# Kernel optimization log

Hardware: AMD Instinct MI355X
Metric: run time of the kernel (lower is better)

Reference implementation:

```python
"""One inference step (prompt group + sample group) of a 4-layer conditioned hybrid decoder trunk.

Each layer: adaLN-modulated RMSNorm -> ONE combined input projection whose columns are split into
  [pool-mixer input (W_A) | q (W_B) | k (KV_W) | v (KV_W) | S5 input (W_C) | 3 branch gates (3*D_MODEL)],
three parallel causal token mixers on that shared projection
  A: multi-scale trailing-mean pooling (windows 2/4/8/16 on 4 channel groups), pool(x)-x, per-group linear, per-channel scale
  B: sliding-window (128) grouped-query attention with per-head sinks, partial rotary (first quarter of head dims)
  C: S5-style complex-diagonal SSM, 32 MIMO groups of 16 channels -> 64 complex states each, ZOH, associative scan, GELU + GLU
each branch projected to D_MODEL, merged by per-channel sigmoid gates, ONE output projection, gated residual add;
then adaLN-modulated RMSNorm -> SwiGLU FFN -> gated residual add. Final RMSNorm.

Inputs: x_prompt (BATCH, SEQ, D_MODEL), x_sample (DEC_BATCH, DEC_SEQ, D_MODEL),
  cache_win_k / cache_win_v (DEPTH, DEC_BATCH, WIN_BUF, KV_HEADS, HEAD_DIM)  [last WIN_BUF=min(WINDOW,PAST_LEN) rotated k / v rows],
  state_pool (DEPTH, DEC_BATCH, POOL_BUF, W_A)  [last 15 pooling-input rows],
  state_ssm_re / state_ssm_im (DEPTH, DEC_BATCH, SSM_GROUPS, SSM_STATE)  [complex SSM state],
  c_prompt (BATCH, D_MODEL), c_sample (DEC_BATCH, D_MODEL), then the weights.
Output tuple:
  (y_prompt (BATCH, SEQ, D_MODEL), y_sample (DEC_BATCH, DEC_SEQ, D_MODEL),
   new_win_k_prompt (DEPTH, BATCH, WINDOW, KV_HEADS, HEAD_DIM), new_win_v_prompt (same),
   new_pool_prompt (DEPTH, BATCH, POOL_BUF, W_A),
   new_ssm_re_prompt (DEPTH, BATCH, SSM_GROUPS, SSM_STATE), new_ssm_im_prompt (same),
   new_win_k_sample (DEPTH, DEC_BATCH, WIN_BUF, KV_HEADS, HEAD_DIM), new_win_v_sample (same),
   new_pool_sample (DEPTH, DEC_BATCH, POOL_BUF, W_A),
   new_ssm_re_sample (DEPTH, DEC_BATCH, SSM_GROUPS, SSM_STATE), new_ssm_im_sample (same))
"""
import math
import jax, jax.numpy as jnp
from jax import lax

D_MODEL = 1024
BATCH = 8
SEQ = 2048
DEPTH = 4
DEC_BATCH = 128
DEC_SEQ = 4
PAST_LEN = 8192

W_A = D_MODEL // 2
POOL_WINDOWS = (2, 4, 8, 16)
POOL_GROUP = W_A // len(POOL_WINDOWS)
POOL_BUF = max(POOL_WINDOWS) - 1
HEAD_DIM = 64
N_HEADS = (D_MODEL // 2) // HEAD_DIM
KV_HEADS = 2
Q_PER_KV = N_HEADS // KV_HEADS
W_B = N_HEADS * HEAD_DIM
KV_W = KV_HEADS * HEAD_DIM
WINDOW = 128
BLOCK = WINDOW
ROT_DIM = HEAD_DIM // 4
ROPE_THETA = 500000.0
W_C = D_MODEL // 2
SSM_CH = 16
SSM_GROUPS = W_C // SSM_CH
SSM_STATE = 64
N_BRANCH = 3
D_FF = -(-(8 * D_MODEL // 3) // 256) * 256
EPS = 1e-6
IN_SPLITS = (W_A, W_A + W_B, W_A + W_B + KV_W, W_A + W_B + 2 * KV_W, W_A + W_B + 2 * KV_W + W_C)
IN_COLS = W_A + W_B + 2 * KV_W + W_C + N_BRANCH * D_MODEL


def _rmsnorm(x, g):
    xf = x.astype(jnp.float32)
    r = lax.rsqrt(jnp.mean(xf * xf, axis=-1, keepdims=True) + EPS)
    return (xf * r).astype(x.dtype) * g


def _rope(x, pos):
    f32 = jnp.float32
    inv = ROPE_THETA ** (-jnp.arange(0, ROT_DIM, 2, dtype=f32) / ROT_DIM)
    ang = pos.astype(f32)[:, None] * inv[None, :]
    cos = jnp.cos(ang)[None, :, None, :]
    sin = jnp.sin(ang)[None, :, None, :]
    xr = x[..., :ROT_DIM].astype(f32)
    x1, x2 = xr[..., : ROT_DIM // 2], xr[..., ROT_DIM // 2:]
    rot = jnp.concatenate([x1 * cos - x2 * sin, x2 * cos + x1 * sin], axis=-1).astype(x.dtype)
    return jnp.concatenate([rot, x[..., ROT_DIM:]], axis=-1)


def _sink_attend(s, mask, sinks, v, eq_pv):
    s = jnp.where(mask, s, -jnp.inf)
    sk = sinks.astype(jnp.float32).reshape(KV_HEADS, Q_PER_KV, 1, 1)
    m = jnp.maximum(jnp.max(s, axis=-1, keepdims=True), sk)
    p = jnp.exp(s - m)
    den = jnp.sum(p, axis=-1, keepdims=True) + jnp.exp(sk - m)
    return jnp.einsum(eq_pv, (p / den).astype(v.dtype), v)


def _swa_prompt(q, k, v, sinks):
    bsz, seq = q.shape[:2]
    nb = seq // BLOCK
    qb = q.reshape(bsz, nb, BLOCK, KV_HEADS, Q_PER_KV, HEAD_DIM)

    def band(t):
        tb = t.reshape(bsz, nb, BLOCK, KV_HEADS, HEAD_DIM)
        prev = jnp.concatenate([jnp.zeros_like(tb[:, :1]), tb[:, :-1]], axis=1)
        return jnp.concatenate([prev, tb], axis=2)

    kb, vb = band(k), band(v)
    s = jnp.einsum("bnqgrd,bnkgd->bngrqk", qb, kb, preferred_element_type=jnp.float32) * (HEAD_DIM ** -0.5)
    qi = jnp.arange(BLOCK)[:, None]
    kj = jnp.arange(2 * BLOCK)[None, :]
    diff = BLOCK + qi - kj
    in_band = (diff >= 0) & (diff < WINDOW)
    blk = jnp.arange(nb)[:, None, None]
    mask = in_band[None] & ((blk > 0) | (kj >= BLOCK)[None])
    mask = mask[None, :, None, None]
    o = _sink_attend(s, mask, sinks, vb, "bngrqk,bnkgd->bnqgrd")
    return o.reshape(bsz, seq, W_B), k[:, -WINDOW:], v[:, -WINDOW:]


def _swa_sample(q, k, v, ck, cv, pos, sinks):
    bsz, t = q.shape[:2]
    wb = ck.shape[1]
    ke = jnp.concatenate([ck, k], axis=1)
    ve = jnp.concatenate([cv, v], axis=1)
    kpos = PAST_LEN - wb + jnp.arange(wb + t, dtype=jnp.int32)
    diff = pos[:, None] - kpos[None, :]
    mask = (diff >= 0) & (diff < WINDOW)
    qg = q.reshape(bsz, t, KV_HEADS, Q_PER_KV, HEAD_DIM)
    s = jnp.einsum("bqgrd,bkgd->bgrqk", qg, ke, preferred_element_type=jnp.float32) * (HEAD_DIM ** -0.5)
    o = _sink_attend(s, mask, sinks, ve, "bgrqk,bkgd->bqgrd")
    return o.reshape(bsz, t, W_B), ke[:, -wb:], ve[:, -wb:]


def _pool_mix(xa, prev, pos, pool_w, pool_scale):
    t = xa.shape[1]
    xe = jnp.concatenate([prev, xa], axis=1)
    cs = jnp.cumsum(xe.astype(jnp.float32), axis=1)
    cs = jnp.concatenate([jnp.zeros_like(cs[:, :1]), cs], axis=1)
    end = cs[:, POOL_BUF + 1:]
    outs = []
    for g, w in enumerate(POOL_WINDOWS):
        lo, hi = g * POOL_GROUP, (g + 1) * POOL_GROUP
        start = cs[:, POOL_BUF + 1 - w: POOL_BUF + 1 - w + t, lo:hi]
        cnt = jnp.minimum(pos + 1, w).astype(jnp.float32)[None, :, None]
        d = ((end[..., lo:hi] - start) / cnt - xa[..., lo:hi].astype(jnp.float32)).astype(xa.dtype)
        outs.append(d @ pool_w[g])
    y = jnp.concatenate(outs, axis=-1) * pool_scale
    return y, xe[:, -POOL_BUF:]


def _lin_combine(left, right):
    return (left[0] * right[0], right[0] * left[1] + right[1])


def _s5(u, h0_re, h0_im, a_re, a_im, log_dt, b_re, b_im, c_re, c_im, d, w_glu):
    f32 = jnp.float32
    bsz, t = u.shape[:2]
    uf = u.astype(f32).reshape(bsz, t, SSM_GROUPS, SSM_CH)
    a = lax.complex(a_re.astype(f32), a_im.astype(f32))
    dt = jnp.exp(log_dt.astype(f32))[:, None]
    a_bar = jnp.exp(a * dt)
    b = lax.complex(b_re.astype(f32), b_im.astype(f32))
    b_bar = ((a_bar - 1.0) / a)[..., None] * b
    drive = jnp.einsum("gpc,btgc->btgp", b_bar, uf.astype(jnp.complex64))
    h0 = lax.complex(h0_re.astype(f32), h0_im.astype(f32))
    drive = drive.at[:, 0].add(a_bar[None] * h0)
    decay = jnp.broadcast_to(a_bar, drive.shape)
    _, h = lax.associative_scan(_lin_combine, (decay, drive), axis=1)
    cm = lax.complex(c_re.astype(f32), c_im.astype(f32))
    y = jnp.einsum("gcp,btgp->btgc", cm, h).real + d.astype(f32).reshape(SSM_GROUPS, SSM_CH) * uf
    y = jax.nn.gelu(y.reshape(bsz, t, W_C)).astype(u.dtype)
    y = y * jax.nn.sigmoid(y @ w_glu)
    h_last = h[:, -1]
    return y, h_last.real.astype(h0_re.dtype), h_last.imag.astype(h0_re.dtype)


def _layer(x, c, pos, win_k, win_v, pool_prev, h0_re, h0_im, lp):
    bsz, t, _ = x.shape
    if pool_prev is None:
        pool_prev = jnp.zeros((bsz, POOL_BUF, W_A), x.dtype)
        h0_re = jnp.zeros((bsz, SSM_GROUPS, SSM_STATE), x.dtype)
        h0_im = jnp.zeros((bsz, SSM_GROUPS, SSM_STATE), x.dtype)
    mod = jax.nn.silu(c) @ lp["w_ada"] + lp["b_ada"]
    sh1, sc1, g1, sh2, sc2, g2 = [m[:, None, :] for m in jnp.split(mod, 6, axis=-1)]
    h = _rmsnorm(x, lp["norm1_g"]) * (1.0 + sc1) + sh1
    z = h @ lp["w_in"]
    xa, q, k, v, u, gates = jnp.split(z, list(IN_SPLITS), axis=-1)
    q = _rope(q.reshape(bsz, t, N_HEADS, HEAD_DIM), pos)
    k = _rope(k.reshape(bsz, t, KV_HEADS, HEAD_DIM), pos)
    v = v.reshape(bsz, t, KV_HEADS, HEAD_DIM)
    ya, pool_new = _pool_mix(xa, pool_prev, pos, lp["pool_w"], lp["pool_scale"])
    if win_k is None:
        yb, k_new, v_new = _swa_prompt(q, k, v, lp["attn_sinks"])
    else:
        yb, k_new, v_new = _swa_sample(q, k, v, win_k, win_v, pos, lp["attn_sinks"])
    yc, hre, him = _s5(u, h0_re, h0_im, lp["ssm_a_re"], lp["ssm_a_im"], lp["ssm_log_dt"], lp["ssm_b_re"],
                       lp["ssm_b_im"], lp["ssm_c_re"], lp["ssm_c_im"], lp["ssm_d"], lp["w_glu"])
    ga, gb, gc = jnp.split(jax.nn.sigmoid(gates), N_BRANCH, axis=-1)
    merged = ga * (ya @ lp["w_branch_a"]) + gb * (yb @ lp["w_branch_b"]) + gc * (yc @ lp["w_branch_c"])
    x = x + g1 * (merged @ lp["w_out"])
    h2 = _rmsnorm(x, lp["norm2_g"]) * (1.0 + sc2) + sh2
    a_up, b_up = jnp.split(h2 @ lp["w_ffn_in"], 2, axis=-1)
    x = x + g2 * ((jax.nn.silu(a_up) * b_up) @ lp["w_ffn_out"])
    return x, k_new, v_new, pool_new, hre, him


def setup_inputs(seed: int = 0) -> dict:
    key = jax.random.key(seed)
    ks = iter(jax.random.split(key, 48))
    f32 = jnp.float32

    def nrm(shape, s=1.0):
        return s * jax.random.normal(next(ks), shape, f32)

    L, D = DEPTH, D_MODEL
    win = min(WINDOW, PAST_LEN)
    n_idx = jnp.arange(SSM_STATE, dtype=f32)
    return {
        "x_prompt": nrm((BATCH, SEQ, D)),
        "x_sample": nrm((DEC_BATCH, DEC_SEQ, D)),
        "cache_win_k": nrm((L, DEC_BATCH, win, KV_HEADS, HEAD_DIM)),
        "cache_win_v": nrm((L, DEC_BATCH, win, KV_HEADS, HEAD_DIM)),
        "state_pool": nrm((L, DEC_BATCH, POOL_BUF, W_A)),
        "state_ssm_re": nrm((L, DEC_BATCH, SSM_GROUPS, SSM_STATE), 0.5),
        "state_ssm_im": nrm((L, DEC_BATCH, SSM_GROUPS, SSM_STATE), 0.5),
        "c_prompt": nrm((BATCH, D)),
        "c_sample": nrm((DEC_BATCH, D)),
        "norm1_g": 1.0 + nrm((L, D), 0.05),
        "norm2_g": 1.0 + nrm((L, D), 0.05),
        "w_ada": nrm((L, D, 6 * D), 0.5 * D ** -0.5),
        "b_ada": nrm((L, 6 * D), 0.02),
        "w_in": nrm((L, D, IN_COLS), D ** -0.5),
        "pool_w": nrm((L, len(POOL_WINDOWS), POOL_GROUP, POOL_GROUP), POOL_GROUP ** -0.5),
        "pool_scale": 1.0 + nrm((L, W_A), 0.1),
        "attn_sinks": nrm((L, N_HEADS), 0.5),
        "ssm_a_re": -0.5 * jnp.exp(nrm((L, SSM_GROUPS, SSM_STATE), 0.05)),
        "ssm_a_im": math.pi * n_idx + nrm((L, SSM_GROUPS, SSM_STATE), 0.05),
        "ssm_log_dt": jax.random.uniform(next(ks), (L, SSM_GROUPS), f32, math.log(1e-3), math.log(1e-1)),
        "ssm_b_re": nrm((L, SSM_GROUPS, SSM_STATE, SSM_CH), (2 * SSM_CH) ** -0.5),
        "ssm_b_im": nrm((L, SSM_GROUPS, SSM_STATE, SSM_CH), (2 * SSM_CH) ** -0.5),
        "ssm_c_re": nrm((L, SSM_GROUPS, SSM_CH, SSM_STATE), SSM_STATE ** -0.5),
        "ssm_c_im": nrm((L, SSM_GROUPS, SSM_CH, SSM_STATE), SSM_STATE ** -0.5),
        "ssm_d": nrm((L, W_C)),
        "w_glu": nrm((L, W_C, W_C), W_C ** -0.5),
        "w_branch_a": nrm((L, W_A, D), W_A ** -0.5),
        "w_branch_b": nrm((L, W_B, D), W_B ** -0.5),
        "w_branch_c": nrm((L, W_C, D), W_C ** -0.5),
        "w_out": nrm((L, D, D), D ** -0.5),
        "w_ffn_in": nrm((L, D, 2 * D_FF), D ** -0.5),
        "w_ffn_out": nrm((L, D_FF, D), D_FF ** -0.5),
        "final_norm_g": 1.0 + nrm((D,), 0.05),
    }


def reference(x_prompt, x_sample, cache_win_k, cache_win_v, state_pool, state_ssm_re, state_ssm_im,
              c_prompt, c_sample, norm1_g, norm2_g, w_ada, b_ada, w_in, pool_w, pool_scale, attn_sinks,
              ssm_a_re, ssm_a_im, ssm_log_dt, ssm_b_re, ssm_b_im, ssm_c_re, ssm_c_im, ssm_d, w_glu,
              w_branch_a, w_branch_b, w_branch_c, w_out, w_ffn_in, w_ffn_out, final_norm_g):
    pos_p = jnp.arange(x_prompt.shape[1], dtype=jnp.int32)
    pos_s = PAST_LEN + jnp.arange(x_sample.shape[1], dtype=jnp.int32)
    hp, hs = x_prompt, x_sample
    pk, pv, ppool, pre, pim = [], [], [], [], []
    sk, sv, spool, sre, sim = [], [], [], [], []
    for l in range(DEPTH):
        lp = dict(norm1_g=norm1_g[l], norm2_g=norm2_g[l], w_ada=w_ada[l], b_ada=b_ada[l], w_in=w_in[l],
                  pool_w=pool_w[l], pool_scale=pool_scale[l], attn_sinks=attn_sinks[l],
                  ssm_a_re=ssm_a_re[l], ssm_a_im=ssm_a_im[l], ssm_log_dt=ssm_log_dt[l],
                  ssm_b_re=ssm_b_re[l], ssm_b_im=ssm_b_im[l], ssm_c_re=ssm_c_re[l], ssm_c_im=ssm_c_im[l],
                  ssm_d=ssm_d[l], w_glu=w_glu[l], w_branch_a=w_branch_a[l], w_branch_b=w_branch_b[l],
                  w_branch_c=w_branch_c[l], w_out=w_out[l], w_ffn_in=w_ffn_in[l], w_ffn_out=w_ffn_out[l])
        hp, k1, v1, po1, r1, i1 = _layer(hp, c_prompt, pos_p, None, None, None, None, None, lp)
        pk.append(k1); pv.append(v1); ppool.append(po1); pre.append(r1); pim.append(i1)
        hs, k2, v2, po2, r2, i2 = _layer(hs, c_sample, pos_s, cache_win_k[l], cache_win_v[l], state_pool[l],
                                         state_ssm_re[l], state_ssm_im[l], lp)
        sk.append(k2); sv.append(v2); spool.append(po2); sre.append(r2); sim.append(i2)
    y_prompt = _rmsnorm(hp, final_norm_g)
    y_sample = _rmsnorm(hs, final_norm_g)
    return (y_prompt, y_sample,
            jnp.stack(pk), jnp.stack(pv), jnp.stack(ppool), jnp.stack(pre), jnp.stack(pim),
            jnp.stack(sk), jnp.stack(sv), jnp.stack(spool), jnp.stack(sre), jnp.stack(sim))
```

## Files before the change

### kernel.hip

```cpp
#include <hip/hip_runtime.h>
#include <hip/hip_cooperative_groups.h>
#include <cstdio>
#include <cstdint>
#include <cmath>
namespace cg = cooperative_groups;

#ifndef MK_MULTI
#define MK_MULTI 0
#endif

__device__ __forceinline__ int lane_id_v() { int l; asm volatile("v_mbcnt_lo_u32_b32 %0, -1, 0\n\tv_mbcnt_hi_u32_b32 %0, -1, %0" : "=v"(l)); return l; }
__device__ __forceinline__ float shx(float v, int mask, int lane) { return __builtin_bit_cast(float, __builtin_amdgcn_ds_bpermute((lane ^ mask) << 2, __builtin_bit_cast(int, v))); }

__device__ __forceinline__ float shx32(float v, int upper  ) { const unsigned x = __builtin_bit_cast(unsigned, v); auto r = __builtin_amdgcn_permlane32_swap(x, x, false, false); return __builtin_bit_cast(float, upper ? r[0] : r[1]); }
__device__ __forceinline__ float shx16(float v, int odd  ) { const unsigned x = __builtin_bit_cast(unsigned, v); auto r = __builtin_amdgcn_permlane16_swap(x, x, false, false); return __builtin_bit_cast(float, odd ? r[0] : r[1]); }

namespace cfg {
constexpr int D = 1024, MP = 16384, MS = 512, M = MP + MS, SEQ = 2048, NBAT = 136, DEPTH = 4;
constexpr int IN_COLS = 4864, DFF = 2816, NMOD = 6 * D * DEPTH;
constexpr size_t OFF_Y = 0;
constexpr size_t OFF_KP = (size_t)M * D;
constexpr size_t OFF_VP = OFF_KP + (size_t)4 * 8 * 128 * 128;
constexpr size_t OFF_PP = OFF_VP + (size_t)4 * 8 * 128 * 128;
constexpr size_t OFF_SRP = OFF_PP + (size_t)4 * 8 * 15 * 512;
constexpr size_t OFF_SIP = OFF_SRP + (size_t)4 * 8 * 32 * 64;
constexpr size_t OFF_KS = OFF_SIP + (size_t)4 * 8 * 32 * 64;
constexpr size_t OFF_VS = OFF_KS + (size_t)4 * 128 * 128 * 128;
constexpr size_t OFF_PS = OFF_VS + (size_t)4 * 128 * 128 * 128;
constexpr size_t OFF_SRS = OFF_PS + (size_t)4 * 128 * 15 * 512;
constexpr size_t OFF_SIS = OFF_SRS + (size_t)4 * 128 * 32 * 64;
constexpr size_t OUT_TOTAL = OFF_SIS + (size_t)4 * 128 * 32 * 64;
static_assert(OUT_TOTAL == 41533440, "output size");
constexpr size_t MiB = 1u << 20;
constexpr size_t WS_WIN = 1 * MiB;
constexpr size_t WS_WGLU = WS_WIN + 38 * MiB;
constexpr size_t WS_WBR = WS_WGLU + 2 * MiB;
constexpr size_t WS_WOUT = WS_WBR + 12 * MiB;
constexpr size_t WS_WFI = WS_WOUT + 8 * MiB;
constexpr size_t WS_WFO = WS_WFI + 44 * MiB;
constexpr size_t WS_MOD = WS_WFO + 22 * MiB;
constexpr size_t WS_CA = WS_MOD + 13 * MiB;
constexpr size_t WS_TAB = WS_CA + 1 * MiB;
constexpr size_t WS_H = WS_TAB + 2 * MiB;
constexpr size_t WS_XA = WS_H + 33 * MiB;
constexpr size_t WS_U = WS_XA + 33 * MiB;
constexpr size_t WS_Q = WS_U + 33 * MiB;
constexpr size_t WS_K = WS_Q + 17 * MiB;
constexpr size_t WS_V = WS_K + 5 * MiB;
constexpr size_t WS_DYY = WS_V + 5 * MiB;
constexpr size_t WS_YC0 = WS_DYY + 50 * MiB;
constexpr size_t WS_GT = WS_YC0 + 17 * MiB;
constexpr size_t WS_END = WS_GT + 99 * MiB;
static_assert((size_t)M * 512 * 2 * 3 <= 50 * MiB && (size_t)M * 3072 * 2 <= 99 * MiB && (size_t)M * 1024 * 2 <= 33 * MiB, "ws map");
constexpr size_t TB_ROPEC = 0;
constexpr size_t TB_ROPES = 65664;
constexpr size_t TB_ABAR = 131328;
constexpr size_t TB_ABAR256 = TB_ABAR + 65536;
constexpr size_t TB_BBF = 262400;
constexpr size_t TB_CF = TB_BBF + 524288;
static_assert(TB_CF + 524288 <= 2 * MiB, "tables");
constexpr int LDS_BYTES = 147456;
constexpr int NPHASE = 2 + 9 * DEPTH + 1;
}

namespace pg8 {
#define PG8_LAS __attribute__((address_space(3)))
typedef unsigned short bf16_t;
typedef short bf16x8 __attribute__((ext_vector_type(8)));
typedef float f32x4 __attribute__((ext_vector_type(4)));
typedef unsigned u32x4 __attribute__((ext_vector_type(4)));
constexpr int BM = 256, BK = 64, HALF = 128, HTB = HALF * BK * 2  , STAGE_BYTES = 8 * HTB, NXCD = 8, WGM = 8;

__host__ __device__ __forceinline__ int lds_byte(int r, int c) { const int st = (r >> 4) * 2 + (c >> 5), rr = r & 15, cc = c & 31, ob = rr * 64 + cc * 2; return st * 1024 + (ob ^ (((ob >> 9) & 1) << 5)); }
__host__ __device__ __forceinline__ void stage_rc(int b, int& R, int& C) { const int st = b / 1024, sb = b % 1024, swz = sb ^ (((sb >> 9) & 1) << 5); R = (st >> 1) * 16 + swz / 64; C = (st & 1) * 32 + (swz % 64) / 2; }
__host__ __device__ __forceinline__ int perm32(int rho) { const int n = rho >> 4, i = rho & 15; return 8 * (i >> 2) + 4 * n + (i & 3); }

struct Unit { int pm, pn, k0; };
struct Gemm { const bf16_t* A; const bf16_t* Bt; int M, N, K, lda, ldb; };

struct StaticOrder {
    int nM, nN, nwg, G, c;
    __host__ __device__ void init(int M, int N, int G_, int c_) { nM = M / BM; nN = N / BM; nwg = nM * nN; G = G_; c = c_; }
    __host__ __device__ bool next(int i, Unit& u) const {
        const long L = (long)i * G + c; if (L >= nwg) return false;
        int wgid = (int)L; { const int q = nwg / NXCD, r = nwg % NXCD, xcd = wgid % NXCD, off = wgid / NXCD; wgid = (xcd < r ? xcd * (q + 1) : r * (q + 1) + (xcd - r) * q) + off; }
        const int nig = WGM * nN, gid = wgid / nig, fm = gid * WGM, gsz = (nM - fm) < WGM ? (nM - fm) : WGM;
        u.pm = fm + ((wgid % nig) % gsz); u.pn = (wgid % nig) / gsz; u.k0 = 0; return true;
    }
    __device__ __forceinline__ void a_ready(const Unit&) const {}
    __device__ __forceinline__ void done(const Unit&) const {}
};

__device__ __forceinline__ unsigned cvt_pk_bf16(float lo, float hi) { unsigned r; asm volatile("v_cvt_pk_bf16_f32 %0, %1, %2" : "=v"(r) : "v"(lo), "v"(hi)); return r; }
typedef unsigned u32x2 __attribute__((ext_vector_type(2)));
__device__ __forceinline__ float sigm(float x) { return __builtin_amdgcn_rcpf(1.f + __expf(-x)); }
__device__ __forceinline__ f32x4 ld_bf4(const bf16_t* p) { const u32x2 w = *(const u32x2*)p; f32x4 r; r[0] = __uint_as_float(w.x << 16); r[1] = __uint_as_float(w.x & 0xffff0000u); r[2] = __uint_as_float(w.y << 16); r[3] = __uint_as_float(w.y & 0xffff0000u); return r; }
__device__ __forceinline__ void st_bf4(bf16_t* p, const f32x4 v) { u32x2 w; w.x = cvt_pk_bf16(v[0], v[1]); w.y = cvt_pk_bf16(v[2], v[3]); *(u32x2*)p = w; }
__device__ __forceinline__ int batch_of(int row) { return row < cfg::MP ? (row >> 11) : 8 + ((row - cfg::MP) >> 2); }

struct EpiMod {
    static constexpr bool PERM = true, AFTER_DRAIN = false;
    float* MOD; const float* bada;
    __device__ __forceinline__ void operator()(const f32x4 (&acc)[2][2][4][2], const Unit& u, int wr, int wc, int fr, int fq) const {
#pragma unroll
        for (int ai = 0; ai < 2; ++ai)
#pragma unroll
            for (int m = 0; m < 4; ++m) { const int row = u.pm * 256 + ai * 128 + wr * 64 + m * 16 + fr;
                if (row < cfg::NBAT) {
#pragma unroll
                    for (int bj = 0; bj < 2; ++bj)
#pragma unroll
                        for (int n = 0; n < 2; ++n) { const int col = u.pn * 256 + bj * 128 + wc * 32 + 8 * fq + 4 * n;
                            *(f32x4*)(MOD + (size_t)row * cfg::NMOD + col) = acc[ai][bj][m][n] + *(const f32x4*)(bada + col); } } }
    }
};

struct EpiIn {
    static constexpr bool PERM = true, AFTER_DRAIN = false;
    float* XA; float* U; bf16_t* Q; bf16_t* KB; bf16_t* VB; bf16_t* GT; const float* ropec; const float* ropes; float* out; int layer;
    __device__ __forceinline__ void operator()(const f32x4 (&acc)[2][2][4][2], const Unit& u, int wr, int wc, int fr, int fq) const {
        const int pn = u.pn;
#pragma unroll
        for (int ai = 0; ai < 2; ++ai)
#pragma unroll
            for (int m = 0; m < 4; ++m) { const int row = u.pm * 256 + ai * 128 + wr * 64 + m * 16 + fr;
#pragma unroll
                for (int bj = 0; bj < 2; ++bj)
#pragma unroll
                    for (int n = 0; n < 2; ++n) { const int tc = bj * 128 + wc * 32 + 8 * fq + 4 * n; f32x4 v = acc[ai][bj][m][n];
                        if (pn < 2) { *(f32x4*)(XA + (size_t)row * 512 + pn * 256 + tc) = v; }
                        else if (pn <= 4) {
                            const bool isv = (pn == 4 && bj == 1);
                            if (!isv && (wc & 1) == 0) {
                                const int tix = row < cfg::MP ? (row & 2047) : 2048 + (row & 3);
                                const f32x4 cs = *(const f32x4*)(ropec + tix * 8 + 4 * n), sn = *(const f32x4*)(ropes + tix * 8 + 4 * n);
#pragma unroll
                                for (int i = 0; i < 4; ++i) { const float p = shx16(v[i], fq & 1); const float rv = v[i] * cs[i] + (fq == 0 ? -p : p) * sn[i]; v[i] = fq < 2 ? rv : v[i]; }
                            }
                            if (pn < 4) st_bf4(Q + (size_t)row * 512 + (pn - 2) * 256 + tc, v);
                            else { st_bf4((bj == 0 ? KB : VB) + (size_t)row * 128 + (tc & 127), v);
                                bool w = false; size_t o = 0;
                                if (row < cfg::MP) { const int t = row & 2047; if (t >= 1920) { w = true; o = (bj == 0 ? cfg::OFF_KP : cfg::OFF_VP) + ((size_t)(layer * 8 + (row >> 11)) * 128 + (t - 1920)) * 128 + (tc & 127); } }
                                else { const int rs = row - cfg::MP; w = true; o = (bj == 0 ? cfg::OFF_KS : cfg::OFF_VS) + ((size_t)(layer * 128 + (rs >> 2)) * 128 + 124 + (rs & 3)) * 128 + (tc & 127); }
                                if (w) *(f32x4*)(out + o) = v; }
                        }
                        else if (pn < 7) { *(f32x4*)(U + (size_t)row * 512 + (pn - 5) * 256 + tc) = v; }
                        else { f32x4 s; s[0] = sigm(v[0]); s[1] = sigm(v[1]); s[2] = sigm(v[2]); s[3] = sigm(v[3]); st_bf4(GT + (size_t)row * 3072 + (pn - 7) * 256 + tc, s); }
                    } }
    }
};

struct EpiGlu {
    static constexpr bool PERM = true, AFTER_DRAIN = false;
    const bf16_t* YC0; bf16_t* YC;
    __device__ __forceinline__ void operator()(const f32x4 (&acc)[2][2][4][2], const Unit& u, int wr, int wc, int fr, int fq) const {
#pragma unroll
        for (int ai = 0; ai < 2; ++ai)
#pragma unroll
            for (int m = 0; m < 4; ++m) { const int row = u.pm * 256 + ai * 128 + wr * 64 + m * 16 + fr;
#pragma unroll
                for (int bj = 0; bj < 2; ++bj)
#pragma unroll
                    for (int n = 0; n < 2; ++n) { const int col = u.pn * 256 + bj * 128 + wc * 32 + 8 * fq + 4 * n; const f32x4 v = acc[ai][bj][m][n];
                        const f32x4 y0 = ld_bf4(YC0 + (size_t)row * 512 + col); f32x4 o;
#pragma unroll
                        for (int i = 0; i < 4; ++i) o[i] = y0[i] * sigm(v[i]);
                        st_bf4(YC + (size_t)row * 512 + col, o); } }
    }
};

struct EpiMerge {
    static constexpr bool PERM = true, AFTER_DRAIN = false;
    const bf16_t* GT; float* M32; bf16_t* M16;
    __device__ __forceinline__ void operator()(const f32x4 (&acc)[2][2][4][2], const Unit& u, int wr, int wc, int fr, int fq) const {
        const int br = u.pm / 66, pm = u.pm - br * 66, pn = u.pn & 3;
        if (br > 0) asm volatile("s_waitcnt vmcnt(0)" ::: "memory");
#pragma unroll
        for (int ai = 0; ai < 2; ++ai)
#pragma unroll
            for (int m = 0; m < 4; ++m) { const int row = pm * 256 + ai * 128 + wr * 64 + m * 16 + fr;
#pragma unroll
                for (int bj = 0; bj < 2; ++bj)
#pragma unroll
                    for (int n = 0; n < 2; ++n) { const int col = pn * 256 + bj * 128 + wc * 32 + 8 * fq + 4 * n; const f32x4 v = acc[ai][bj][m][n];
                        const f32x4 g = ld_bf4(GT + (size_t)row * 3072 + br * 1024 + col);
                        float* mp = M32 + (size_t)row * 1024 + col;
                        if (br == 0) { *(f32x4*)mp = g * v; }
                        else if (br == 1) { *(f32x4*)mp = *(const f32x4*)mp + g * v; }
                        else { st_bf4(M16 + (size_t)row * 1024 + col, *(const f32x4*)mp + g * v); } } }
    }
};

struct EpiRes {
    static constexpr bool PERM = true, AFTER_DRAIN = false;
    const float* xin; float* X; const float* MODG;
    __device__ __forceinline__ void operator()(const f32x4 (&acc)[2][2][4][2], const Unit& u, int wr, int wc, int fr, int fq) const {
        const float* gp = MODG + (size_t)(u.pm >> 3) * cfg::NMOD + u.pn * 256 + wc * 32 + 8 * fq;
        f32x4 g[2][2];
#pragma unroll
        for (int bj = 0; bj < 2; ++bj)
#pragma unroll
            for (int n = 0; n < 2; ++n) g[bj][n] = *(const f32x4*)(gp + bj * 128 + n * 4);
#pragma unroll
        for (int ai = 0; ai < 2; ++ai)
#pragma unroll
            for (int m = 0; m < 4; ++m) { const int row = u.pm * 256 + ai * 128 + wr * 64 + m * 16 + fr;
#pragma unroll
                for (int bj = 0; bj < 2; ++bj)
#pragma unroll
                    for (int n = 0; n < 2; ++n) { const size_t o = (size_t)row * 1024 + u.pn * 256 + bj * 128 + wc * 32 + 8 * fq + 4 * n;
                        *(f32x4*)(X + o) = *(const f32x4*)(xin + o) + g[bj][n] * acc[ai][bj][m][n]; } }
    }
};

struct EpiPart {
    static constexpr bool PERM = true, AFTER_DRAIN = false;
    float* P; const bf16_t* GT; int nks;
    __device__ __forceinline__ void operator()(const f32x4 (&acc)[2][2][4][2], const Unit& u, int wr, int wc, int fr, int fq) const {
        const int br = u.pm / 66, pmr = u.pm - br * 66 - 64, pn = u.pn & 3, slice = br * nks + (u.k0 >> 7);
#pragma unroll
        for (int ai = 0; ai < 2; ++ai)
#pragma unroll
            for (int m = 0; m < 4; ++m) { const int rs = pmr * 256 + ai * 128 + wr * 64 + m * 16 + fr;
#pragma unroll
                for (int bj = 0; bj < 2; ++bj)
#pragma unroll
                    for (int n = 0; n < 2; ++n) { const int col = pn * 256 + bj * 128 + wc * 32 + 8 * fq + 4 * n; f32x4 v = acc[ai][bj][m][n];
                        if (GT) v = v * ld_bf4(GT + (size_t)(cfg::MP + rs) * 3072 + br * 1024 + col);
                        *(f32x4*)(P + ((size_t)slice * 512 + rs) * 1024 + col) = v; } }
    }
};

struct EpiFfn {
    static constexpr bool PERM = true, AFTER_DRAIN = false;
    bf16_t* ACT;
    __device__ __forceinline__ void operator()(const f32x4 (&acc)[2][2][4][2], const Unit& u, int wr, int wc, int fr, int fq) const {
#pragma unroll
        for (int ai = 0; ai < 2; ++ai)
#pragma unroll
            for (int m = 0; m < 4; ++m) { const int row = u.pm * 256 + ai * 128 + wr * 64 + m * 16 + fr;
#pragma unroll
                for (int n = 0; n < 2; ++n) { const int col = u.pn * 128 + wc * 32 + 8 * fq + 4 * n; const f32x4 a = acc[ai][0][m][n], b = acc[ai][1][m][n]; f32x4 o;
#pragma unroll
                    for (int i = 0; i < 4; ++i) o[i] = a[i] * sigm(a[i]) * b[i];
                    st_bf4(ACT + (size_t)row * cfg::DFF + col, o); } }
    }
};

struct BranchOrder {
    int G, c;
    __host__ __device__ bool next(int i, Unit& u) const { const int tile = c + (i / 3) * G; if (tile >= 256) return false; const int br = i % 3; u.pm = br * 66 + (tile >> 2); u.pn = br * 4 + (tile & 3); u.k0 = 0; return true; }
    __device__ __forceinline__ void a_ready(const Unit&) const {}
    __device__ __forceinline__ void done(const Unit&) const {}
};
struct SplitOrder {
    int G, c, nks, nbr;
    __host__ __device__ bool next(int i, Unit& u) const { const int j = c + i * G; if (j >= 8 * nbr * nks) return false; const int ks = j % nks, t = j / nks, br = t % nbr, tile = t / nbr;
        u.pm = br * 66 + 64 + (tile >> 2); u.pn = br * 4 + (tile & 3); u.k0 = ks * 128; return true; }
    __device__ __forceinline__ void a_ready(const Unit&) const {}
    __device__ __forceinline__ void done(const Unit&) const {}
};

template <class Epi, class Sched, bool ALIGN_EPI = false, bool SP2 = false>
__device__ __forceinline__ void gemm_phase(PG8_LAS unsigned char* lds, const Gemm g, const Sched& S, const Epi& E, const int tid_in) {
    int tid_l = tid_in; asm volatile("" : "+v"(tid_l));
    const int tid = tid_l, wid = __builtin_amdgcn_readfirstlane(tid >> 6), lane = tid & 63, wr = wid >> 2, wc = wid & 3, fr = lane & 15, fq = lane >> 4;
    const int K = g.K, nt = K / BK, lda = g.lda ? g.lda : K, ldb = lda;
    unsigned voffA[2], voffB[2];
#pragma unroll
    for (int i = 0; i < 2; ++i) { int R, C; stage_rc(tid * 16 + i * 8192, R, C); const int Rb = Epi::PERM ? ((R & ~31) + perm32(R & 31)) : R;
        voffA[i] = (unsigned)(R * lda + C) * 2u; voffB[i] = (unsigned)(Rb * ldb + C) * 2u; }
    const size_t kstep = (size_t)(BK * 2);
    const size_t hstepA = (size_t)HALF * lda * 2, hstepB = (size_t)HALF * ldb * 2;
    const size_t tstepA = 2 * hstepA, tstepB = 2 * hstepB;
    const unsigned ldsw = (unsigned)wid * 1024u;
    const int aoff = lds_byte(wr * 64 + fr, fq * 8), boff = lds_byte(wc * 32 + fr, fq * 8);
#define PG8_SA(b, h) (((b) * 2 + (h)) * HTB)
#define PG8_SB(b, h) ((4 + (b) * 2 + (h)) * HTB)
#define PG8_STAGE(bufoff, gbase, voff) do { _Pragma("unroll") for (int _i = 0; _i < 2; ++_i) \
        __builtin_amdgcn_global_load_lds((const unsigned*)((const char*)(gbase) + (voff)[_i]), (PG8_LAS unsigned*)(lds + (bufoff) + ldsw + _i * 8192), 16, 0, 0); } while (0)
#define PG8_LDA(dst, b, h) do { _Pragma("unroll") for (int m = 0; m < 4; ++m) _Pragma("unroll") for (int k = 0; k < 2; ++k) dst[m][k] = *(const PG8_LAS bf16x8*)(lds + PG8_SA(b, h) + aoff + m * 2048 + k * 1024); } while (0)
#define PG8_LDB(dst, b, h) do { _Pragma("unroll") for (int n = 0; n < 2; ++n) _Pragma("unroll") for (int k = 0; k < 2; ++k) dst[n][k] = *(const PG8_LAS bf16x8*)(lds + PG8_SB(b, h) + boff + n * 2048 + k * 1024); } while (0)
#define PG8_MMA(ai, bj, At, Bt) do { __builtin_amdgcn_s_setprio(1); _Pragma("unroll") for (int m = 0; m < 4; ++m) _Pragma("unroll") for (int n = 0; n < 2; ++n) _Pragma("unroll") for (int k = 0; k < 2; ++k) \
        acc[ai][bj][m][n] = __builtin_amdgcn_mfma_f32_16x16x32_bf16(Bt[n][k], At[m][k], acc[ai][bj][m][n], 0, 0, 0); __builtin_amdgcn_s_setprio(0); } while (0)
#define PG8_WAIT_V(n) asm volatile("s_waitcnt vmcnt(" #n ")" ::: "memory")
#define PG8_WAIT_L(n) asm volatile("s_waitcnt lgkmcnt(" #n ")" ::: "memory")
#define PG8_BAR __builtin_amdgcn_s_barrier()
#define PG8_SCHED __builtin_amdgcn_sched_barrier(0)
    Unit cur, nxt; int ui = 0;
    if (!S.next(0, cur)) return;
    f32x4 acc[2][2][4][2];
#pragma unroll
    for (int a = 0; a < 2; ++a)
#pragma unroll
        for (int b = 0; b < 2; ++b)
#pragma unroll
            for (int m = 0; m < 4; ++m)
#pragma unroll
                for (int n = 0; n < 2; ++n) acc[a][b][m][n] = (f32x4){0.f, 0.f, 0.f, 0.f};
    bf16x8 At[4][2], B0[2][2], B1[2][2];
    const char* cA = (const char*)g.A + (size_t)cur.pm * tstepA + (size_t)cur.k0 * 2; const char* cB = (const char*)g.Bt + (size_t)cur.pn * tstepB + (size_t)cur.k0 * 2;
    S.a_ready(cur);
    if constexpr (SP2) {
        PG8_STAGE(PG8_SB(0, 0), cB, voffB); PG8_STAGE(PG8_SB(0, 1), cB + hstepB, voffB); PG8_STAGE(PG8_SA(0, 0), cA, voffA); PG8_STAGE(PG8_SA(0, 1), cA + hstepA, voffA);
        if (wr == 1) PG8_BAR;
        PG8_WAIT_V(2); PG8_BAR;
        PG8_STAGE(PG8_SB(1, 0), cB + kstep, voffB); PG8_STAGE(PG8_SA(1, 0), cA + kstep, voffA); PG8_STAGE(PG8_SB(1, 1), cB + hstepB + kstep, voffB);
        PG8_WAIT_V(6); PG8_BAR;
    } else {
        PG8_STAGE(PG8_SB(0, 0), cB, voffB); PG8_STAGE(PG8_SA(0, 0), cA, voffA); PG8_STAGE(PG8_SB(0, 1), cB + hstepB, voffB); PG8_STAGE(PG8_SA(0, 1), cA + hstepA, voffA);
        if (wr == 1) PG8_BAR;
        PG8_WAIT_V(4); PG8_BAR;
        PG8_STAGE(PG8_SB(1, 0), cB + kstep, voffB); PG8_STAGE(PG8_SA(1, 0), cA + kstep, voffA); PG8_STAGE(PG8_SB(1, 1), cB + hstepB + kstep, voffB);
        PG8_WAIT_V(6); PG8_BAR;
    }
    for (;;) {
        const bool has_next = S.next(ui + 1, nxt);
        const char* nA = has_next ? (const char*)g.A + (size_t)nxt.pm * tstepA + (size_t)nxt.k0 * 2 : cA; const char* nB = has_next ? (const char*)g.Bt + (size_t)nxt.pn * tstepB + (size_t)nxt.k0 * 2 : cB;
        for (int t = 0; t < nt; t += 2) {
            const bool last = (t == nt - 2);
            const char* a1 = cA + (size_t)(t + 1) * kstep;
            const char* a2 = last ? nA : cA + (size_t)(t + 2) * kstep; const char* b2 = last ? nB : cB + (size_t)(t + 2) * kstep;
            const char* a3 = a2 + kstep; const char* b3 = b2 + kstep;
            if (last && has_next) S.a_ready(nxt);
            if constexpr (SP2) {
            PG8_LDB(B0, 0, 0); PG8_LDB(B1, 0, 1); PG8_SCHED; PG8_LDA(At, 0, 0); PG8_STAGE(PG8_SA(1, 1), a1 + hstepA, voffA);
            PG8_WAIT_V(8); PG8_WAIT_L(0); PG8_BAR; PG8_MMA(0, 0, At, B0); PG8_MMA(0, 1, At, B1); PG8_BAR; PG8_SCHED;
            PG8_LDA(At, 0, 1); PG8_STAGE(PG8_SB(0, 0), b2, voffB); PG8_STAGE(PG8_SB(0, 1), b2 + hstepB, voffB); PG8_STAGE(PG8_SA(0, 0), a2, voffA);
            PG8_WAIT_V(8); PG8_WAIT_L(0); PG8_BAR; PG8_MMA(1, 0, At, B0); PG8_MMA(1, 1, At, B1); PG8_BAR; PG8_SCHED;
            PG8_LDB(B0, 1, 0); PG8_LDB(B1, 1, 1); PG8_SCHED; PG8_LDA(At, 1, 0); PG8_STAGE(PG8_SA(0, 1), a2 + hstepA, voffA);
            PG8_WAIT_V(8); PG8_WAIT_L(0); PG8_BAR; PG8_MMA(0, 0, At, B0); PG8_MMA(0, 1, At, B1); PG8_BAR; PG8_SCHED;
            PG8_LDA(At, 1, 1); PG8_STAGE(PG8_SB(1, 0), b3, voffB); PG8_STAGE(PG8_SB(1, 1), b3 + hstepB, voffB); PG8_STAGE(PG8_SA(1, 0), a3, voffA);
            PG8_WAIT_V(8); PG8_WAIT_L(0); PG8_BAR; PG8_MMA(1, 0, At, B0); PG8_MMA(1, 1, At, B1); PG8_BAR; PG8_SCHED;
            } else {
            PG8_LDB(B0, 0, 0); PG8_SCHED; PG8_LDA(At, 0, 0); PG8_STAGE(PG8_SA(1, 1), a1 + hstepA, voffA);
            PG8_WAIT_L(8); PG8_BAR; PG8_WAIT_L(0); PG8_MMA(0, 0, At, B0); PG8_BAR; PG8_SCHED;
            PG8_LDB(B1, 0, 1); PG8_STAGE(PG8_SB(0, 0), b2, voffB);
            PG8_BAR; PG8_WAIT_L(0); PG8_MMA(0, 1, At, B1); PG8_BAR;
            PG8_LDA(At, 0, 1); PG8_STAGE(PG8_SA(0, 0), a2, voffA);
            PG8_BAR; PG8_WAIT_L(0); PG8_MMA(1, 0, At, B0); PG8_BAR; PG8_SCHED;
            PG8_STAGE(PG8_SB(0, 1), b2 + hstepB, voffB);
            PG8_WAIT_V(6); PG8_BAR; PG8_MMA(1, 1, At, B1); PG8_BAR;
            PG8_LDB(B0, 1, 0); PG8_SCHED; PG8_LDA(At, 1, 0); PG8_STAGE(PG8_SA(0, 1), a2 + hstepA, voffA);
            PG8_WAIT_L(8); PG8_BAR; PG8_WAIT_L(0); PG8_MMA(0, 0, At, B0); PG8_BAR; PG8_SCHED;
            PG8_LDB(B1, 1, 1); PG8_STAGE(PG8_SB(1, 0), b3, voffB);
            PG8_BAR; PG8_WAIT_L(0); PG8_MMA(0, 1, At, B1); PG8_BAR;
            PG8_LDA(At, 1, 1); PG8_STAGE(PG8_SA(1, 0), a3, voffA);
            PG8_BAR; PG8_WAIT_L(0); PG8_MMA(1, 0, At, B0); PG8_BAR; PG8_SCHED;
            PG8_STAGE(PG8_SB(1, 1), b3 + hstepB, voffB);
            PG8_WAIT_V(6); PG8_BAR; PG8_MMA(1, 1, At, B1); PG8_BAR;
            }
        }
        if constexpr (ALIGN_EPI) { if (wr == 0) PG8_BAR; }
        if constexpr (!Epi::AFTER_DRAIN) { E(acc, cur, wr, wc, fr, fq); S.done(cur); }
        if (!has_next) break;
#pragma unroll
        for (int a = 0; a < 2; ++a)
#pragma unroll
            for (int b = 0; b < 2; ++b)
#pragma unroll
                for (int m = 0; m < 4; ++m)
#pragma unroll
                    for (int n = 0; n < 2; ++n) acc[a][b][m][n] = (f32x4){0.f, 0.f, 0.f, 0.f};
        cur = nxt; cA = nA; cB = nB; ++ui;
        if constexpr (ALIGN_EPI) { if (wr == 1) PG8_BAR; }
    }
    PG8_WAIT_V(0);
    if constexpr (!ALIGN_EPI) { if (wr == 0) PG8_BAR; }
    PG8_BAR;
    if constexpr (Epi::AFTER_DRAIN) { E.fused(acc, cur, wr, wc, fr, fq, lds, wid, lane); S.done(cur); }
#undef PG8_SA
#undef PG8_SB
#undef PG8_STAGE
#undef PG8_LDA
#undef PG8_LDB
#undef PG8_MMA
#undef PG8_WAIT_V
#undef PG8_WAIT_L
#undef PG8_BAR
#undef PG8_SCHED
}
}

#define LAS __attribute__((address_space(3)))
#define DI __device__ __forceinline__
typedef unsigned short bf16_t;
typedef short bf16x8 __attribute__((ext_vector_type(8)));
typedef short s16x4 __attribute__((ext_vector_type(4)));
typedef float f32x4 __attribute__((ext_vector_type(4)));
typedef float f32x16 __attribute__((ext_vector_type(16)));
typedef unsigned u32x4 __attribute__((ext_vector_type(4)));
typedef unsigned u32x2 __attribute__((ext_vector_type(2)));
using pg8::cvt_pk_bf16; using pg8::sigm; using pg8::ld_bf4; using pg8::st_bf4; using pg8::batch_of;
using namespace cfg;

DI float bf2f(bf16_t b) { return __uint_as_float((unsigned)b << 16); }
DI unsigned f2bf(float f) { unsigned u = __float_as_uint(f); return (u + 0x7fffu + ((u >> 16) & 1u)) >> 16; }
DI float wave_sum(float v, int lane) {
#pragma unroll
    for (int o = 1; o < 64; o <<= 1) v += shx(v, o, lane);
    return v;
}
DI float wave_max(float v, int lane) {
#pragma unroll
    for (int o = 1; o < 64; o <<= 1) v = fmaxf(v, shx(v, o, lane));
    return v;
}
DI bf16x8 pack8(const f32x4 a, const f32x4 b) { u32x4 p; p.x = cvt_pk_bf16(a[0], a[1]); p.y = cvt_pk_bf16(a[2], a[3]); p.z = cvt_pk_bf16(b[0], b[1]); p.w = cvt_pk_bf16(b[2], b[3]); return __builtin_bit_cast(bf16x8, p); }
#define MFMA16(a, b, c) __builtin_amdgcn_mfma_f32_16x16x32_bf16((a), (b), (c), 0, 0, 0)
#define MFMA32(a, b, c) __builtin_amdgcn_mfma_f32_32x32x16_bf16((a), (b), (c), 0, 0, 0)

#define XB_TMO      128
#define XB_XCNT(j)  (256  + 64 * (j))
#define XB_XSUB(j)  (1280 + 64 * (j))
#define XB_XGEN(j)  (2304 + 64 * (j))
#define XB_TOP      3328
#define XB_TOPGEN   3392
#define XCD_BAR_WORDS 3456
#define XB_SPIN_CAP (1u << 18)

__device__ __forceinline__ unsigned xb_ld(unsigned* p)              { return __hip_atomic_load(p, __ATOMIC_RELAXED, __HIP_MEMORY_SCOPE_AGENT); }
__device__ __forceinline__ unsigned xb_add(unsigned* p, unsigned v) { return __hip_atomic_fetch_add(p, v, __ATOMIC_RELAXED, __HIP_MEMORY_SCOPE_AGENT); }
__device__ __forceinline__ unsigned xb_xcc_id() { return (unsigned)__builtin_amdgcn_s_getreg((3 << 11) | 20) & 0xFu; }
#define XB_SPIN(cond, bar) do { unsigned _sp = 0; while (cond) { __builtin_amdgcn_s_sleep(1); \
    if ((++_sp & 255u) == 0u) { if (xb_ld(&(bar)[XB_TMO])) break; if (_sp > XB_SPIN_CAP) { atomicAdd(&(bar)[XB_TMO], 1u); break; } } } } while (0)

struct XcdBarrier {
    unsigned* bar; unsigned x;
    volatile LAS unsigned* st;
};

__device__ __forceinline__ XcdBarrier xcd_barrier_post(unsigned* bar, volatile LAS unsigned* st) {
    XcdBarrier b; b.bar = bar; b.x = xb_xcc_id(); b.st = st;
    if (threadIdx.x == 0) (void)xb_add(&bar[XB_XCNT(b.x)], 1u);
    return b;
}
__device__ __forceinline__ void xcd_barrier_complete(unsigned* bar, unsigned x, unsigned& nloc, unsigned& nx) {
    const unsigned G = gridDim.x * gridDim.y * gridDim.z;
    unsigned sum, cnt, mine, sp = 0u;
    for (;;) {
        sum = 0u; cnt = 0u; mine = 0u;
#pragma unroll
        for (unsigned j = 0; j < 16; ++j) { const unsigned c = xb_ld(&bar[XB_XCNT(j)]); sum += c; cnt += (c > 0u) ? 1u : 0u; mine = (j == x) ? c : mine; }
        if (sum == G) break;
        __builtin_amdgcn_s_sleep(1);
        if ((++sp & 255u) == 0u) { if (xb_ld(&bar[XB_TMO])) break; if (sp > XB_SPIN_CAP) { atomicAdd(&bar[XB_TMO], 1u); break; } }
    }
    nloc = mine > 0u ? mine : 1u; nx = cnt > 0u ? cnt : 1u;
}

__device__ __forceinline__ void xcd_barrier(const XcdBarrier& b) {
    asm volatile("s_waitcnt vmcnt(0)" ::: "memory");
    __syncthreads();
    if (threadIdx.x == 0) {
        unsigned* bar = b.bar;
        __builtin_amdgcn_s_waitcnt(0);
        unsigned nloc = b.st[0], nx = b.st[1];
        if (nloc == 0u) { xcd_barrier_complete(bar, b.x, nloc, nx); b.st[0] = nloc; b.st[1] = nx; }
        const unsigned old = xb_add(&bar[XB_XSUB(b.x)], 1u);
        const unsigned gen = old / nloc;
        if (old + 1u == (gen + 1u) * nloc) {
            __builtin_amdgcn_fence(__ATOMIC_RELEASE, "agent");
            asm volatile("s_waitcnt vmcnt(0)" ::: "memory");
            const unsigned og = xb_add(&bar[XB_TOP], 1u);
            const unsigned tg = og / nx;
            if (og + 1u == (tg + 1u) * nx) xb_add(&bar[XB_TOPGEN], 1u);
            else XB_SPIN(xb_ld(&bar[XB_TOPGEN]) == tg, bar);
            __builtin_amdgcn_fence(__ATOMIC_ACQUIRE, "agent");
            xb_add(&bar[XB_XGEN(b.x)], 1u);
            asm volatile("s_waitcnt vmcnt(0)" ::: "memory");
        } else {
            XB_SPIN(xb_ld(&bar[XB_XGEN(b.x)]) == gen, bar);
            __builtin_amdgcn_fence(__ATOMIC_ACQUIRE, "agent");
            asm volatile("s_waitcnt vmcnt(0)" ::: "memory");
        }
    }
    __syncthreads();
}

#ifndef MIXM
#define MIXM 0
#endif
#ifndef SYNC2
#define SYNC2 0
#endif
#ifndef REPM
#define REPM 0
#endif
#ifndef GM
#define GM 0xff
#endif
#ifndef PHM
#define PHM 0xff
#endif
struct Args { const float* in[33]; float* out; unsigned char* ws; unsigned long long rfix[8]; int ph_lo, ph_hi; };
typedef const Args __attribute__((address_space(4)))* ArgsP;

DI void tr_item(const float* W, int K, int N, bf16_t* WT, int k0, int n0, int drow0, LAS float* scr, int lane) {
#pragma unroll 8
    for (int i = 0; i < 32; ++i) { const int kk = 2 * i + (lane >> 5); scr[kk * 33 + (lane & 31)] = W[(size_t)(k0 + kk) * N + n0 + (lane & 31)]; }
    asm volatile("s_waitcnt lgkmcnt(0)" ::: "memory");
    const int c = lane & 7;
#pragma unroll
    for (int j = 0; j < 4; ++j) { const int n = (lane >> 3) + 8 * j; const LAS float* s = scr + (8 * c) * 33 + n;
        u32x4 o; o.x = cvt_pk_bf16(s[0 * 33], s[1 * 33]); o.y = cvt_pk_bf16(s[2 * 33], s[3 * 33]); o.z = cvt_pk_bf16(s[4 * 33], s[5 * 33]); o.w = cvt_pk_bf16(s[6 * 33], s[7 * 33]);
        *(u32x4*)(WT + (size_t)(drow0 + n) * K + k0 + 8 * c) = o; }
    asm volatile("s_waitcnt lgkmcnt(0)" ::: "memory");
}
#define FOLD_LD(dst, ii) do { const float* pr_ = Pw + ((size_t)g * 128 + ((k0 & 127) + 2 * (ii) + hi)) * 128 + jc * 32; _Pragma("unroll") for (int j4 = 0; j4 < 8; ++j4) dst[j4] = *(const f32x4*)(pr_ + 4 * j4); } while (0)
#define FOLD_FMA(src, ii) do { float acc = 0.f; _Pragma("unroll") for (int j4 = 0; j4 < 8; ++j4) acc += src[j4][0] * w[4 * j4] + src[j4][1] * w[4 * j4 + 1] + src[j4][2] * w[4 * j4 + 2] + src[j4][3] * w[4 * j4 + 3]; \
        LAS float* sp = scr + (2 * (ii) + hi) * 33 + nn; if (jc == 0) *sp = acc; else *sp += acc; } while (0)
DI void fold_item(const float* Pw  , const float* Sc  , const float* Wa  , bf16_t* WT  , int k0, int n0, LAS float* scr, int lane) {
    const int g = k0 >> 7, nn = lane & 31, hi = lane >> 5;
    for (int jc = 0; jc < 4; ++jc) {
        float w[32];
#pragma unroll
        for (int jj = 0; jj < 32; ++jj) { const int j = g * 128 + jc * 32 + jj; w[jj] = Sc[j] * Wa[(size_t)j * 1024 + n0 + nn]; }
        f32x4 pa[8], pb[8];
        FOLD_LD(pa, 0);
#pragma unroll 1
        for (int i = 0; i < 16; i += 2) { FOLD_LD(pb, i + 1); FOLD_FMA(pa, i); if (i + 2 < 16) FOLD_LD(pa, i + 2); FOLD_FMA(pb, i + 1); }
    }
    asm volatile("s_waitcnt lgkmcnt(0)" ::: "memory");
    { const int c = lane & 3, n0l = lane >> 2;
#pragma unroll
      for (int j = 0; j < 2; ++j) { const int n = n0l + 16 * j; const LAS float* s = scr + (8 * c) * 33 + n;
          u32x4 o; o.x = cvt_pk_bf16(s[0 * 33], s[1 * 33]); o.y = cvt_pk_bf16(s[2 * 33], s[3 * 33]); o.z = cvt_pk_bf16(s[4 * 33], s[5 * 33]); o.w = cvt_pk_bf16(s[6 * 33], s[7 * 33]);
          *(u32x4*)(WT + (size_t)(n0 + n) * 512 + k0 + 8 * c) = o; } }
    asm volatile("s_waitcnt lgkmcnt(0)" ::: "memory");
}
DI void sincos_frac(float f  , float& c, float& s) { s = __builtin_amdgcn_sinf(f); c = __builtin_amdgcn_cosf(f); }

DI void convert_layer(ArgsP a, int l, LAS float* scr, int gw, int NGW, int lane) {
    unsigned char* ws = a->ws;
    constexpr int I_IN = 16 * 152, I_GLU = 8 * 16, I_BR = 8 * 32, I_OUT = 16 * 32, I_FI = 16 * 176, I_FO = 44 * 32, I_FOLD = 16 * 32;
    constexpr int PER_L = I_IN + I_GLU + 2 * I_BR + I_OUT + I_FI + I_FO + I_FOLD;
    for (int it = gw; it < PER_L; it += NGW) {
        int r = it;
        if (r < I_FOLD) { fold_item(a->in[14] + (size_t)l * 4 * 128 * 128, a->in[15] + l * 512, a->in[26] + (size_t)l * 512 * 1024, (bf16_t*)(ws + WS_WBR) + (size_t)l * 3072 * 512, (r >> 5) * 32, (r & 31) * 32, scr, lane); continue; } r -= I_FOLD;
        if (r < I_IN) { const int kb = r / 152, nb = r % 152; tr_item(a->in[13] + (size_t)l * 1024 * IN_COLS, 1024, IN_COLS, (bf16_t*)(ws + WS_WIN) + (size_t)l * IN_COLS * 1024, kb * 64, nb * 32, nb * 32, scr, lane); continue; } r -= I_IN;
        if (r < I_GLU) { const int kb = r / 16, nb = r % 16; tr_item(a->in[25] + (size_t)l * 512 * 512, 512, 512, (bf16_t*)(ws + WS_WGLU) + (size_t)l * 512 * 512, kb * 64, nb * 32, nb * 32, scr, lane); continue; } r -= I_GLU;
        if (r < I_BR) { const int kb = r / 32, nb = r % 32; tr_item(a->in[27] + (size_t)l * 512 * 1024, 512, 1024, (bf16_t*)(ws + WS_WBR) + (size_t)l * 3072 * 512, kb * 64, nb * 32, 1024 + nb * 32, scr, lane); continue; } r -= I_BR;
        if (r < I_BR) { const int kb = r / 32, nb = r % 32; tr_item(a->in[28] + (size_t)l * 512 * 1024, 512, 1024, (bf16_t*)(ws + WS_WBR) + (size_t)l * 3072 * 512, kb * 64, nb * 32, 2048 + nb * 32, scr, lane); continue; } r -= I_BR;
        if (r < I_OUT) { const int kb = r / 32, nb = r % 32; tr_item(a->in[29] + (size_t)l * 1024 * 1024, 1024, 1024, (bf16_t*)(ws + WS_WOUT) + (size_t)l * 1024 * 1024, kb * 64, nb * 32, nb * 32, scr, lane); continue; } r -= I_OUT;
        if (r < I_FI) { const int kb = r / 176, nb = r % 176; const int n0 = nb * 32, half = n0 / DFF, j = n0 - half * DFF;
            tr_item(a->in[30] + (size_t)l * 1024 * 2 * DFF, 1024, 2 * DFF, (bf16_t*)(ws + WS_WFI) + (size_t)l * 2 * DFF * 1024, kb * 64, n0, 256 * (j >> 7) + 128 * half + (j & 127), scr, lane); continue; } r -= I_FI;
        { const int kb = r / 32, nb = r % 32; tr_item(a->in[31] + (size_t)l * DFF * 1024, DFF, 1024, (bf16_t*)(ws + WS_WFO) + (size_t)l * 1024 * DFF, kb * 64, nb * 32, nb * 32, scr, lane); }
    }
}
DI void prologue(ArgsP a, LAS unsigned char* lds, int tid) {
    const int lane = tid & 63, wave = tid >> 6;
    const int gw = blockIdx.x * 8 + wave, NGW = gridDim.x * 8;
    const int gt = blockIdx.x * 512 + tid, NT = gridDim.x * 512;
    unsigned char* ws = a->ws;
    LAS float* scr = (LAS float*)(lds + wave * 16384);
    constexpr int I_ADA = 16 * 192;
    for (int it = gw; it < 4 * I_ADA; it += NGW) { const int l = it & 3, r = it >> 2, kb = r / 192, nb = r % 192;
        tr_item(a->in[11] + (size_t)l * 1024 * 6144, 1024, 6144, (bf16_t*)(ws + WS_GT), kb * 64, nb * 32, l * 6144 + nb * 32, scr, lane); }
    for (int l = 0; l < DEPTH; ++l) convert_layer(a, l, scr, (gw + l * (NGW / 4)) % NGW, NGW, lane);
    { bf16_t* CA = (bf16_t*)(ws + WS_CA);
      for (int i = gt; i < 256 * 1024; i += NT) { const int r = i >> 10, c = i & 1023; float v = 0.f;
          if (r < 8) v = a->in[7][r * 1024 + c]; else if (r < NBAT) v = a->in[8][(r - 8) * 1024 + c];
          CA[i] = (bf16_t)f2bf(v * sigm(v)); } }
    { float* rc = (float*)(ws + WS_TAB + TB_ROPEC); float* rs = (float*)(ws + WS_TAB + TB_ROPES);
      for (int i = gt; i < 2052 * 8; i += NT) { const int ti = i >> 3, j = i & 7; const int pos = ti < 2048 ? ti : 8192 + (ti - 2048);
          const unsigned long long fx = (unsigned long long)pos * a->rfix[j];
          float c, s; sincos_frac((float)(unsigned)(fx >> 40) * 5.9604644775390625e-08f, c, s); rc[i] = c; rs[i] = s; } }
    { float* AB = (float*)(ws + WS_TAB + TB_ABAR); float* AB256 = (float*)(ws + WS_TAB + TB_ABAR256); bf16_t* BBF = (bf16_t*)(ws + WS_TAB + TB_BBF);
      for (int i = gt; i < 4 * 32 * 64; i += NT) { const int lg = i >> 6, p = i & 63;
          const float dt = expf(a->in[19][lg]); const float ar = a->in[17][i], ai = a->in[18][i];
          const float x = ar * dt; const float yt = ai * dt * 0.15915494309189535f;
          float c, s; sincos_frac(yt, c, s); float ch, sh; sincos_frac(0.5f * yt, ch, sh);
          const float em1 = x * (1.f + x * (0.5f + x * (0.16666667f + x * (0.041666668f + x * 0.0083333338f))));
          const float ex = 1.f + em1;
          const float abr = ex * c, abi = ex * s;
          const float nr = em1 * c - (sh + sh) * sh, ni = abi;
          const float den = 1.f / (ar * ar + ai * ai);
          const float cr = (nr * ar + ni * ai) * den, ci = (ni * ar - nr * ai) * den;
          AB[2 * i] = abr; AB[2 * i + 1] = abi;
          float pr = abr, pi = abi;
#pragma unroll
          for (int k = 0; k < 8; ++k) { const float t = pr * pr - pi * pi; pi = (pr + pr) * pi; pr = t; }
          AB256[2 * i] = pr; AB256[2 * i + 1] = pi;
          const float* br = a->in[20] + (size_t)i * 16; const float* bi = a->in[21] + (size_t)i * 16;
          const int st = p >> 5;
#pragma unroll
          for (int half = 0; half < 2; ++half) { u32x4 ore, oim; unsigned* pre = (unsigned*)&ore; unsigned* pim = (unsigned*)&oim; (void)pre; (void)pim;
              float vr[8], vi[8];
#pragma unroll
              for (int j = 0; j < 8; ++j) { const float b_r = br[half * 8 + j], b_i = bi[half * 8 + j]; vr[j] = cr * b_r - ci * b_i; vi[j] = cr * b_i + ci * b_r; }
              ore.x = cvt_pk_bf16(vr[0], vr[1]); ore.y = cvt_pk_bf16(vr[2], vr[3]); ore.z = cvt_pk_bf16(vr[4], vr[5]); ore.w = cvt_pk_bf16(vr[6], vr[7]);
              oim.x = cvt_pk_bf16(vi[0], vi[1]); oim.y = cvt_pk_bf16(vi[2], vi[3]); oim.z = cvt_pk_bf16(vi[4], vi[5]); oim.w = cvt_pk_bf16(vi[6], vi[7]);
              *(u32x4*)(BBF + (((size_t)lg * 4 + 0 + st) * 64 + half * 32 + (p & 31)) * 8) = ore;
              *(u32x4*)(BBF + (((size_t)lg * 4 + 2 + st) * 64 + half * 32 + (p & 31)) * 8) = oim; } } }
    { bf16_t* CF = (bf16_t*)(ws + WS_TAB + TB_CF);
      for (int i = gt; i < 4 * 32 * 4 * 64; i += NT) { const int ln = i & 63, ks = (i >> 6) & 3, lg = i >> 8; const int c = ln & 15, quad = ln >> 4;
          float v[8];
#pragma unroll
          for (int j = 0; j < 8; ++j) { const int k = ks * 32 + quad * 8 + j; v[j] = k < 64 ? a->in[22][((size_t)lg * 16 + c) * 64 + k] : -a->in[23][((size_t)lg * 16 + c) * 64 + (k - 64)]; }
          u32x4 o; o.x = cvt_pk_bf16(v[0], v[1]); o.y = cvt_pk_bf16(v[2], v[3]); o.z = cvt_pk_bf16(v[4], v[5]); o.w = cvt_pk_bf16(v[6], v[7]);
          *(u32x4*)(CF + (size_t)i * 8) = o; } }
    { for (int i = gt; i < 4 * 128 * 124 * 32; i += NT) { const int c4 = i & 31, j = (i >> 5) % 124, lb = (i >> 5) / 124;
          *(f32x4*)(a->out + OFF_KS + ((size_t)lb * 128 + j) * 128 + c4 * 4) = *(const f32x4*)(a->in[2] + ((size_t)lb * 128 + j + 4) * 128 + c4 * 4);
          *(f32x4*)(a->out + OFF_VS + ((size_t)lb * 128 + j) * 128 + c4 * 4) = *(const f32x4*)(a->in[3] + ((size_t)lb * 128 + j + 4) * 128 + c4 * 4); }
      for (int i = gt; i < 4 * 128 * 11 * 128; i += NT) { const int c4 = i & 127, j = (i >> 7) % 11, lb = (i >> 7) / 11;
          *(f32x4*)(a->out + OFF_PS + ((size_t)lb * 15 + j) * 512 + c4 * 4) = *(const f32x4*)(a->in[4] + ((size_t)lb * 15 + j + 4) * 512 + c4 * 4); } }
}

DI void norm_phase(const float* xp, const float* xs, const float* gvec, const float* MODL  , int sc_off, bf16_t* H, int tid,
                   const float* P, int nparts, const float* pgate, float* X) {
    const int lane = tid & 63, gw = blockIdx.x * 8 + (tid >> 6), NGW = gridDim.x * 8;
    for (int it = gw; it < M; it += NGW) {
        const int row = it < MS ? MP + it : it - MS;
        const int bi = batch_of(row);
        const float* xr = (row < MP ? xp : xs) + (size_t)row * 1024; const float* mr = MODL + (size_t)bi * NMOD;
        f32x4 v[4]; float ss = 0.f;
#pragma unroll
        for (int j = 0; j < 4; ++j) v[j] = *(const f32x4*)(xr + 4 * lane + 256 * j);
        if (row >= MP && nparts > 0) {
            f32x4 s[4];
#pragma unroll
            for (int j = 0; j < 4; ++j) s[j] = (f32x4){0.f, 0.f, 0.f, 0.f};
            for (int p = 0; p < nparts; ++p) { const float* pr = P + ((size_t)p * 512 + (row - MP)) * 1024 + 4 * lane;
#pragma unroll
                for (int j = 0; j < 4; ++j) s[j] += *(const f32x4*)(pr + 256 * j); }
#pragma unroll
            for (int j = 0; j < 4; ++j) { v[j] += *(const f32x4*)(pgate + (size_t)bi * NMOD + 4 * lane + 256 * j) * s[j]; *(f32x4*)(X + (size_t)row * 1024 + 4 * lane + 256 * j) = v[j]; }
        }
#pragma unroll
        for (int j = 0; j < 4; ++j) ss += v[j][0] * v[j][0] + v[j][1] * v[j][1] + v[j][2] * v[j][2] + v[j][3] * v[j][3];
        const float r = rsqrtf(wave_sum(ss, lane) * (1.f / 1024.f) + 1e-6f);
        if (H) {
#pragma unroll
            for (int j = 0; j < 4; ++j) { const int c = 4 * lane + 256 * j; const f32x4 g = *(const f32x4*)(gvec + c), sh = *(const f32x4*)(mr + c), sc = *(const f32x4*)(mr + sc_off + c);
                st_bf4(H + (size_t)row * 1024 + c, v[j] * r * g * (1.f + sc) + sh); }
        } else {
#pragma unroll
            for (int j = 0; j < 4; ++j) { const int c = 4 * lane + 256 * j; *(f32x4*)(X + (size_t)row * 1024 + c) = v[j] * r * *(const f32x4*)(gvec + c); }
        }
    }
}

template <int W>
DI void pool_run(const float* XA, bf16_t* Dm, float* out, int l, int row0, int c4) {
    const int t0 = row0 & 2047;
    f32x4 x[W + 7];
#pragma unroll
    for (int i = 0; i < W + 7; ++i) { const int dt = i - (W - 1); x[i] = (t0 + dt >= 0) ? *(const f32x4*)(XA + (size_t)(row0 + dt) * 512 + c4) : (f32x4){0.f, 0.f, 0.f, 0.f}; }
    f32x4 s = x[0];
#pragma unroll
    for (int i = 1; i < W - 1; ++i) s += x[i];
#pragma unroll
    for (int k = 0; k < 8; ++k) { s += x[W - 1 + k]; const int t = t0 + k; const float cnt = (float)((t + 1 < W) ? t + 1 : W);
        st_bf4(Dm + (size_t)(row0 + k) * 512 + c4, s * (1.f / cnt) - x[W - 1 + k]);
        if (t >= 2033) *(f32x4*)(out + OFF_PP + ((size_t)(l * 8 + (row0 >> 11)) * 15 + (t - 2033)) * 512 + c4) = x[W - 1 + k];
        s -= x[k]; }
}
DI void pool_phase(ArgsP a, int l, const float* XA, bf16_t* Dm, int tid) {
    const int gt = blockIdx.x * 512 + tid, NT = gridDim.x * 512;
    constexpr int NRUN = MP / 8;
    for (int item = gt; item < 4 * NRUN * 32; item += NT) {
        const int c4l = item & 31, gr = item >> 5, g = gr / NRUN, run = gr - g * NRUN; const int c4 = g * 128 + c4l * 4, row0 = run * 8;
        if (g == 0) pool_run<2>(XA, Dm, a->out, l, row0, c4); else if (g == 1) pool_run<4>(XA, Dm, a->out, l, row0, c4);
        else if (g == 2) pool_run<8>(XA, Dm, a->out, l, row0, c4); else pool_run<16>(XA, Dm, a->out, l, row0, c4);
    }
    for (int idx = gt; idx < MS * 128; idx += NT) {
        const int row = MP + (idx >> 7), c4 = (idx & 127) * 4, w = 2 << (c4 >> 7);
        const f32x4 x = *(const f32x4*)(XA + (size_t)row * 512 + c4); f32x4 sum = x;
        const int rs = row - MP, bs = rs >> 2, t = rs & 3;
        for (int s = 1; s < w; ++s) { const int pos = t - s;
            sum += pos >= 0 ? *(const f32x4*)(XA + (size_t)(row - s) * 512 + c4) : *(const f32x4*)(a->in[4] + ((size_t)(l * 128 + bs) * 15 + 15 + pos) * 512 + c4); }
        *(f32x4*)(a->out + OFF_PS + ((size_t)(l * 128 + bs) * 15 + 11 + t) * 512 + c4) = x;
        st_bf4(Dm + (size_t)row * 512 + c4, sum * (1.f / (float)w) - x);
    }
}

DI void attn_prompt_unit(LAS unsigned char* lds, int unit, const bf16_t* Q, const bf16_t* KB, const bf16_t* VB, bf16_t* YB, const float* sinks, int tid) {
    const int b = unit >> 5, g = (unit >> 4) & 1, nb = unit & 15;
    LAS bf16_t* Ks = (LAS bf16_t*)lds;
    LAS bf16_t* Vt = (LAS bf16_t*)(lds + 36864);
    const int krow0 = b * 2048 + (nb - 1) * 128;
#pragma unroll
    for (int it = 0; it < 4; ++it) {
        const int chunk = tid + 512 * it, j = chunk >> 3, c8 = chunk & 7;
        u32x4 kv = {0u, 0u, 0u, 0u}, vv = {0u, 0u, 0u, 0u};
        if (nb > 0 || j >= 128) { const size_t off = (size_t)(krow0 + j) * 128 + g * 64 + c8 * 8; kv = *(const u32x4*)(KB + off); vv = *(const u32x4*)(VB + off); }
        *(LAS u32x4*)(Ks + j * 72 + c8 * 8) = kv;
        LAS bf16_t* vp = Vt + (c8 * 8) * 264 + j;
        vp[0 * 264] = (bf16_t)(vv.x & 0xffffu); vp[1 * 264] = (bf16_t)(vv.x >> 16); vp[2 * 264] = (bf16_t)(vv.y & 0xffffu); vp[3 * 264] = (bf16_t)(vv.y >> 16);
        vp[4 * 264] = (bf16_t)(vv.z & 0xffffu); vp[5 * 264] = (bf16_t)(vv.z >> 16); vp[6 * 264] = (bf16_t)(vv.w & 0xffffu); vp[7 * 264] = (bf16_t)(vv.w >> 16);
    }
    __syncthreads();
    const int wave = tid >> 6, lane = tid & 63, l15 = lane & 15, quad = lane >> 4;
    const int r = wave >> 1, hq = g * 4 + r;
    const float sc2 = 0.125f * 1.4426950408889634f;
    const float sk2 = sinks[hq] * 1.4426950408889634f;
    const int kt0 = wave & 1;
#pragma unroll 1
    for (int qh = 0; qh < 2; ++qh) {
        const int q0 = (wave & 1) * 64 + qh * 32;
        const int qrow0 = b * 2048 + nb * 128 + q0;
        bf16x8 qf[2][2];
#pragma unroll
        for (int qt = 0; qt < 2; ++qt)
#pragma unroll
            for (int ds = 0; ds < 2; ++ds) qf[qt][ds] = *(const bf16x8*)(Q + (size_t)(qrow0 + qt * 16 + l15) * 512 + hq * 64 + ds * 32 + quad * 8);
        float m2[2], ls[2]; f32x4 o[4][2];
#pragma unroll
        for (int qt = 0; qt < 2; ++qt) { m2[qt] = sk2; ls[qt] = quad == 0 ? 1.f : 0.f;
#pragma unroll
            for (int dt = 0; dt < 4; ++dt) o[dt][qt] = (f32x4){0.f, 0.f, 0.f, 0.f}; }
#pragma unroll 1
        for (int kk = 0; kk < 3; ++kk) {
            const int kt = kt0 + kk;
            if (nb == 0 && kt < 2) continue;
            f32x4 s[4][2];
#pragma unroll
            for (int sub = 0; sub < 4; ++sub) { const LAS bf16_t* kp = Ks + (kt * 64 + sub * 16 + l15) * 72 + quad * 8;
                const bf16x8 k0 = *(const LAS bf16x8*)kp, k1 = *(const LAS bf16x8*)(kp + 32);
#pragma unroll
                for (int qt = 0; qt < 2; ++qt) { s[sub][qt] = MFMA16(k0, qf[qt][0], ((f32x4){0.f, 0.f, 0.f, 0.f})); s[sub][qt] = MFMA16(k1, qf[qt][1], s[sub][qt]); } }
#pragma unroll
            for (int qt = 0; qt < 2; ++qt) { const int i = q0 + qt * 16 + l15; float mx = -INFINITY;
#pragma unroll
                for (int sub = 0; sub < 4; ++sub)
#pragma unroll
                    for (int jj = 0; jj < 4; ++jj) { const int j = kt * 64 + sub * 16 + quad * 4 + jj; const bool valid = (j > i) && (j <= i + 128) && (nb > 0 || j >= 128);
                        const float v = valid ? s[sub][qt][jj] * sc2 : -INFINITY; s[sub][qt][jj] = v; mx = fmaxf(mx, v); }
                mx = fmaxf(mx, shx16(mx, quad & 1)); mx = fmaxf(mx, shx32(mx, quad >> 1));
                const float mn = fmaxf(m2[qt], mx), alpha = __builtin_amdgcn_exp2f(m2[qt] - mn); m2[qt] = mn; float sum = 0.f;
#pragma unroll
                for (int sub = 0; sub < 4; ++sub)
#pragma unroll
                    for (int jj = 0; jj < 4; ++jj) { const float p = __builtin_amdgcn_exp2f(s[sub][qt][jj] - mn); s[sub][qt][jj] = p; sum += p; }
                ls[qt] = ls[qt] * alpha + sum;
#pragma unroll
                for (int dt = 0; dt < 4; ++dt) o[dt][qt] *= alpha; }
#pragma unroll
            for (int s2 = 0; s2 < 2; ++s2) { bf16x8 pf[2];
#pragma unroll
                for (int qt = 0; qt < 2; ++qt) pf[qt] = pack8(s[2 * s2][qt], s[2 * s2 + 1][qt]);
#pragma unroll
                for (int dt = 0; dt < 4; ++dt) { const LAS bf16_t* vp = Vt + (dt * 16 + l15) * 264 + kt * 64 + s2 * 32 + quad * 4;
                    const s16x4 v0 = *(const LAS s16x4*)vp, v1 = *(const LAS s16x4*)(vp + 16);
                    const bf16x8 vf = __builtin_shufflevector(v0, v1, 0, 1, 2, 3, 4, 5, 6, 7);
#pragma unroll
                    for (int qt = 0; qt < 2; ++qt) o[dt][qt] = MFMA16(vf, pf[qt], o[dt][qt]); } }
        }
#pragma unroll
        for (int qt = 0; qt < 2; ++qt) { float lt = ls[qt]; lt += shx16(lt, quad & 1); lt += shx32(lt, quad >> 1); const float inv = 1.f / lt;
            bf16_t* yp = YB + (size_t)(qrow0 + qt * 16 + l15) * 512 + hq * 64 + quad * 4;
#pragma unroll
            for (int dt = 0; dt < 4; ++dt) st_bf4(yp + dt * 16, o[dt][qt] * inv); }
    }
    __syncthreads();
}

DI void attn_sample_task(LAS unsigned char* wl, int task, int l, ArgsP a, const bf16_t* Q, bf16_t* YB, int lane) {
    const int b = task >> 3, h = task & 7, g = h >> 2;
    LAS float* qs = (LAS float*)wl;
    LAS float* ps = qs + 256;
#pragma unroll
    for (int t = 0; t < 4; ++t) qs[t * 64 + lane] = bf2f(Q[(size_t)(MP + b * 4 + t) * 512 + h * 64 + lane]);
    const float* ck = a->in[2] + (size_t)(l * 128 + b) * 128 * 128 + g * 64;
    const float* cv = a->in[3] + (size_t)(l * 128 + b) * 128 * 128 + g * 64;
    const float* nk = a->out + OFF_KS + ((size_t)(l * 128 + b) * 128 + 124) * 128 + g * 64;
    const float* nv = a->out + OFF_VS + ((size_t)(l * 128 + b) * 128 + 124) * 128 + g * 64;
    const float sink = a->in[16][l * 8 + h];
    float mx[4] = {sink, sink, sink, sink};
    for (int rr = 0; rr < 3; ++rr) { const int j = rr * 64 + lane; float s[4] = {0.f, 0.f, 0.f, 0.f};
        if (j < 132) { const float* kp = j < 128 ? ck + (size_t)j * 128 : nk + (size_t)(j - 128) * 128;
#pragma unroll 4
            for (int d4 = 0; d4 < 16; ++d4) { const f32x4 k4 = *(const f32x4*)(kp + 4 * d4);
#pragma unroll
                for (int t = 0; t < 4; ++t) { const f32x4 q4 = *(const LAS f32x4*)(qs + t * 64 + 4 * d4); s[t] += k4[0] * q4[0] + k4[1] * q4[1] + k4[2] * q4[2] + k4[3] * q4[3]; } } }
#pragma unroll
        for (int t = 0; t < 4; ++t) { const bool valid = (j < 132) && (j >= t + 1) && (j <= t + 128); const float v = valid ? s[t] * 0.125f : -INFINITY;
            if (j < 136) ps[t * 136 + j] = v; mx[t] = fmaxf(mx[t], v); } }
    float den[4];
#pragma unroll
    for (int t = 0; t < 4; ++t) { mx[t] = wave_max(mx[t], lane); float sum = 0.f;
        for (int rr = 0; rr < 3; ++rr) { const int j = rr * 64 + lane; if (j < 132) { const float p = __expf(ps[t * 136 + j] - mx[t]); ps[t * 136 + j] = p; sum += p; } }
        den[t] = wave_sum(sum, lane) + __expf(sink - mx[t]); }
    float o[4] = {0.f, 0.f, 0.f, 0.f};
    for (int j = 0; j < 132; ++j) { const float v = (j < 128 ? cv + (size_t)j * 128 : nv + (size_t)(j - 128) * 128)[lane];
#pragma unroll
        for (int t = 0; t < 4; ++t) o[t] += ps[t * 136 + j] * v; }
#pragma unroll
    for (int t = 0; t < 4; ++t) YB[(size_t)(MP + b * 4 + t) * 512 + h * 64 + lane] = (bf16_t)f2bf(o[t] / den[t]);
}

struct S5C { bf16x8 bbf[4]; bf16x8 cf[4]; float are[2], aim[2]; };
DI float gelu_tanh(float y) { const float z = 1.5957691216057308f * (y + 0.044715f * y * y * y); return y * sigm(z); }
template <bool OUT>
DI void s5_tile(const S5C& K, const float* U, int row0, int g, int nruns, int nvalid, float (&hre)[2], float (&him)[2], LAS bf16_t* Hs, const float* dvec, bf16_t* YC0, int lane) {
    const int tok = lane & 31, half = lane >> 5;
    bf16x8 af = {0, 0, 0, 0, 0, 0, 0, 0};
    if (tok < nvalid) { const float* up = U + (size_t)(row0 + tok) * 512 + g * 16 + half * 8; af = pack8(*(const f32x4*)up, *(const f32x4*)(up + 4)); }
    f32x16 z16;
#pragma unroll
    for (int i = 0; i < 16; ++i) z16[i] = 0.f;
    f32x16 dre[2], dim[2];
#pragma unroll
    for (int st = 0; st < 2; ++st) { dre[st] = MFMA32(af, K.bbf[st], z16); dim[st] = MFMA32(af, K.bbf[2 + st], z16); }
#pragma unroll
    for (int r = 0; r < 8; ++r) {
        if (r < nruns) {
            const int hf = r & 1, i0 = 4 * (r >> 1);
            if (half == hf) {
#pragma unroll
                for (int k = 0; k < 4; ++k)
#pragma unroll
                    for (int st = 0; st < 2; ++st) { const float nr = K.are[st] * hre[st] - K.aim[st] * him[st] + dre[st][i0 + k]; const float ni = K.are[st] * him[st] + K.aim[st] * hre[st] + dim[st][i0 + k];
                        hre[st] = nr; him[st] = ni; dre[st][i0 + k] = nr; dim[st][i0 + k] = ni; }
            }
#pragma unroll
            for (int st = 0; st < 2; ++st) { const float pr = __shfl_xor(hre[st], 32), pi = __shfl_xor(him[st], 32); if (half != hf) { hre[st] = pr; him[st] = pi; } }
        }
    }
    if (OUT) {
#pragma unroll
        for (int i = 0; i < 16; ++i) { const int tr = (i & 3) + 8 * (i >> 2) + 4 * half; LAS bf16_t* hp = Hs + tr * 136 + tok;
#pragma unroll
            for (int st = 0; st < 2; ++st) { hp[st * 32] = (bf16_t)f2bf(dre[st][i]); hp[64 + st * 32] = (bf16_t)f2bf(dim[st][i]); } }
        const int l15 = lane & 15, quad = lane >> 4;
#pragma unroll
        for (int tt = 0; tt < 2; ++tt) {
            if (tt * 16 < nvalid) {
                f32x4 acc = {0.f, 0.f, 0.f, 0.f};
#pragma unroll
                for (int ks = 0; ks < 4; ++ks) { const bf16x8 hf8 = *(const LAS bf16x8*)(Hs + (tt * 16 + l15) * 136 + ks * 32 + quad * 8); acc = MFMA16(K.cf[ks], hf8, acc); }
                const int tk = tt * 16 + l15;
                if (tk < nvalid) { const size_t ro = (size_t)(row0 + tk) * 512 + g * 16 + quad * 4;
                    const f32x4 u4 = *(const f32x4*)(U + ro), d4 = *(const f32x4*)(dvec + quad * 4); f32x4 y = acc + d4 * u4;
                    y[0] = gelu_tanh(y[0]); y[1] = gelu_tanh(y[1]); y[2] = gelu_tanh(y[2]); y[3] = gelu_tanh(y[3]);
                    st_bf4(YC0 + ro, y); }
            }
        }
    }
}
DI void s5_load_consts(S5C& K, const unsigned char* ws, int lg, int lane) {
    const bf16_t* BBF = (const bf16_t*)(ws + WS_TAB + TB_BBF); const bf16_t* CF = (const bf16_t*)(ws + WS_TAB + TB_CF); const float* AB = (const float*)(ws + WS_TAB + TB_ABAR);
#pragma unroll
    for (int t = 0; t < 4; ++t) { K.bbf[t] = *(const bf16x8*)(BBF + (((size_t)lg * 4 + t) * 64 + lane) * 8); K.cf[t] = *(const bf16x8*)(CF + (((size_t)lg * 4 + t) * 64 + lane) * 8); }
#pragma unroll
    for (int st = 0; st < 2; ++st) { const int p = st * 32 + (lane & 31); K.are[st] = AB[((size_t)lg * 64 + p) * 2]; K.aim[st] = AB[((size_t)lg * 64 + p) * 2 + 1]; }
}
DI void s5_prompt_task(LAS unsigned char* lds, int task, int l, ArgsP a, const float* U, bf16_t* YC0, int tid) {
    const int b = task >> 5, g = task & 31, lg = l * 32 + g, wave = tid >> 6, lane = tid & 63;
    LAS bf16_t* Hs = (LAS bf16_t*)(lds + wave * 8704);
    LAS float* Es = (LAS float*)(lds + 8 * 8704);
    S5C K; s5_load_consts(K, a->ws, lg, lane);
    const float* dvec = a->in[24] + l * 512 + g * 16;
    const int rowb = b * 2048 + wave * 256;
    float hre[2] = {0.f, 0.f}, him[2] = {0.f, 0.f};
    for (int tl = 0; tl < 8; ++tl) s5_tile<false>(K, U, rowb + tl * 32, g, 8, 32, hre, him, Hs, dvec, YC0, lane);
    if (lane < 32) { Es[(wave * 4 + 0) * 32 + lane] = hre[0]; Es[(wave * 4 + 1) * 32 + lane] = hre[1]; Es[(wave * 4 + 2) * 32 + lane] = him[0]; Es[(wave * 4 + 3) * 32 + lane] = him[1]; }
    __syncthreads();
    { const float* A256 = (const float*)(a->ws + WS_TAB + TB_ABAR256); float pr[2], pi[2];
#pragma unroll
      for (int st = 0; st < 2; ++st) { const int p = st * 32 + (lane & 31); pr[st] = A256[((size_t)lg * 64 + p) * 2]; pi[st] = A256[((size_t)lg * 64 + p) * 2 + 1]; hre[st] = 0.f; him[st] = 0.f; }
      for (int w = 0; w < wave; ++w) {
#pragma unroll
          for (int st = 0; st < 2; ++st) { const float er = Es[(w * 4 + st) * 32 + (lane & 31)], ei = Es[(w * 4 + 2 + st) * 32 + (lane & 31)];
              const float nr = pr[st] * hre[st] - pi[st] * him[st] + er, ni = pr[st] * him[st] + pi[st] * hre[st] + ei; hre[st] = nr; him[st] = ni; } } }
    for (int tl = 0; tl < 8; ++tl) s5_tile<true>(K, U, rowb + tl * 32, g, 8, 32, hre, him, Hs, dvec, YC0, lane);
    if (wave == 7 && lane < 32) {
#pragma unroll
        for (int st = 0; st < 2; ++st) { a->out[OFF_SRP + ((size_t)(l * 8 + b) * 32 + g) * 64 + st * 32 + lane] = hre[st]; a->out[OFF_SIP + ((size_t)(l * 8 + b) * 32 + g) * 64 + st * 32 + lane] = him[st]; } }
    __syncthreads();
}
DI void s5_sample_task(LAS unsigned char* lds, int task, int l, ArgsP a, const float* U, bf16_t* YC0, int tid) {
    const int bs = task >> 5, g = task & 31, lg = l * 32 + g, wave = tid >> 6, lane = tid & 63;
    LAS bf16_t* Hs = (LAS bf16_t*)(lds + wave * 8704);
    S5C K; s5_load_consts(K, a->ws, lg, lane);
    const size_t so = ((size_t)(l * 128 + bs) * 32 + g) * 64;
    float hre[2], him[2];
#pragma unroll
    for (int st = 0; st < 2; ++st) { hre[st] = a->in[5][so + st * 32 + (lane & 31)]; him[st] = a->in[6][so + st * 32 + (lane & 31)]; }
    s5_tile<true>(K, U, MP + bs * 4, g, 1, 4, hre, him, Hs, a->in[24] + l * 512 + g * 16, YC0, lane);
    if (lane < 32) {
#pragma unroll
        for (int st = 0; st < 2; ++st) { a->out[OFF_SRS + so + st * 32 + lane] = hre[st]; a->out[OFF_SIS + so + st * 32 + lane] = him[st]; } }
}

DI void mixers_phase(ArgsP a, LAS unsigned char* lds, int l, int tid) {
    unsigned char* ws = a->ws;
    const float* XA = (const float*)(ws + WS_XA); const float* U = (const float*)(ws + WS_U);
    const bf16_t* Q = (const bf16_t*)(ws + WS_Q); const bf16_t* KB = (const bf16_t*)(ws + WS_K); const bf16_t* VB = (const bf16_t*)(ws + WS_V);
    bf16_t* Dm = (bf16_t*)(ws + WS_DYY); bf16_t* YB = Dm + (size_t)M * 512; bf16_t* YC0 = (bf16_t*)(ws + WS_YC0);
    const int wave = tid >> 6, lane = tid & 63, gw = blockIdx.x * 8 + wave, NGW = gridDim.x * 8;
    for (int rp = 0; rp < 1 + ((MIXM >> 0) & 1); ++rp) for (int u = blockIdx.x; u < 256; u += gridDim.x) attn_prompt_unit(lds, u, Q, KB, VB, YB, a->in[16] + l * 8, tid);
    for (int rp = 0; rp < 1 + ((MIXM >> 1) & 1); ++rp) for (int t = blockIdx.x; t < 256; t += gridDim.x) s5_prompt_task(lds, t, l, a, U, YC0, tid);
    for (int rp = 0; rp < 1 + ((MIXM >> 2) & 1); ++rp) for (int t = gw; t < 4096; t += NGW) s5_sample_task(lds, t, l, a, U, YC0, tid);
    __syncthreads();
    for (int rp = 0; rp < 1 + ((MIXM >> 3) & 1); ++rp) for (int t = gw; t < 1024; t += NGW) attn_sample_task(lds + wave * 4096, t, l, a, Q, YB, lane);
    for (int rp = 0; rp < 1 + ((MIXM >> 4) & 1); ++rp) pool_phase(a, l, XA, Dm, tid);
}

__global__ void __launch_bounds__(512, 2) mega(Args a_unused) {
    extern __shared__ __attribute__((aligned(16))) unsigned char lds_raw[];
    LAS unsigned char* lds = (LAS unsigned char*)lds_raw;
    cg::grid_group grid = cg::this_grid();
    const int wave_s = __builtin_amdgcn_readfirstlane((int)threadIdx.x >> 6);
    volatile LAS unsigned* bst = (volatile LAS unsigned*)(lds + 135168);
    if (threadIdx.x < 2) bst[threadIdx.x] = 0u;
    __syncthreads();
    XcdBarrier xbar = xcd_barrier_post((unsigned*)(((ArgsP)__builtin_amdgcn_kernarg_segment_ptr())->ws), bst);
    const int ph_lo = ((ArgsP)__builtin_amdgcn_kernarg_segment_ptr())->ph_lo, ph_hi = ((ArgsP)__builtin_amdgcn_kernarg_segment_ptr())->ph_hi;
    for (int ph = ph_lo; ph < ph_hi; ++ph) {
        const int kk9 = (ph - 2) % 9;
        const int cls = ph == 0 ? 0 : ph == 1 ? 1 : ph == NPHASE - 1 ? 10 : (kk9 == 0 || kk9 == 6) ? 2 : kk9 == 1 ? 3 : kk9 == 2 ? 4 : kk9 == 3 ? 5 : kk9 == 4 ? 6 : kk9 == 5 ? 7 : kk9 == 7 ? 8 : 9;
        const int nrep = 1 + ((REPM >> cls) & 1);
        for (int rep = 0; rep < nrep; ++rep) {
        ArgsP a = (ArgsP)__builtin_amdgcn_kernarg_segment_ptr(); asm volatile("" : "+s"(a));
        int G = gridDim.x, c = blockIdx.x; asm volatile("" : "+s"(G), "+s"(c));
        unsigned char* ws = a->ws;
        float* X = a->out;
        float* MOD = (float*)(ws + WS_MOD);
        bf16_t* H = (bf16_t*)(ws + WS_H);
        if (ph == 0) { if (PHM & 1) prologue(a, lds, (wave_s * 64 + lane_id_v())); }
        else if (ph == 1) { if (PHM & 4) {
            pg8::Gemm g{(const bf16_t*)(ws + WS_CA), (const bf16_t*)(ws + WS_GT), 256, NMOD, 1024}; pg8::StaticOrder S; S.init(256, NMOD, G, c);
            pg8::EpiMod E{MOD, a->in[12]};
            pg8::gemm_phase<pg8::EpiMod, pg8::StaticOrder, true, true>(lds, g, S, E, wave_s * 64 + lane_id_v()); }
        } else if (ph == NPHASE - 1) norm_phase(X, X, a->in[32], MOD, 0, nullptr, (wave_s * 64 + lane_id_v()), (const float*)(ws + WS_DYY), 22, MOD + 3 * 6144 + 5120, X);
        else {
            const int l = (ph - 2) / 9, k = (ph - 2) % 9;
            const float* xp = l == 0 ? a->in[0] : X; const float* xs = l == 0 ? a->in[1] - (size_t)MP * 1024 : X;
            if (k == 0) norm_phase(xp, xs, a->in[9] + l * 1024, MOD + l * 6144, 1024, H, (wave_s * 64 + lane_id_v()), (const float*)(ws + WS_DYY), l == 0 ? 0 : 22, MOD + (l - 1) * 6144 + 5120, X);
            else if (k == 1) { if (GM & 1) {
                pg8::Gemm g{H, (const bf16_t*)(ws + WS_WIN) + (size_t)l * IN_COLS * 1024, M, IN_COLS, 1024}; pg8::StaticOrder S; S.init(M, IN_COLS, G, c);
                pg8::EpiIn E{(float*)(ws + WS_XA), (float*)(ws + WS_U), (bf16_t*)(ws + WS_Q), (bf16_t*)(ws + WS_K), (bf16_t*)(ws + WS_V), (bf16_t*)(ws + WS_GT),
                             (const float*)(ws + WS_TAB + TB_ROPEC), (const float*)(ws + WS_TAB + TB_ROPES), a->out, l};
                pg8::gemm_phase<pg8::EpiIn, pg8::StaticOrder, true, true>(lds, g, S, E, wave_s * 64 + lane_id_v()); }
            } else if (k == 2) { if (PHM & 2) mixers_phase(a, lds, l, (wave_s * 64 + lane_id_v())); }
            else if (k == 3) { if (GM & 2) {
                pg8::Gemm g{(const bf16_t*)(ws + WS_YC0), (const bf16_t*)(ws + WS_WGLU) + (size_t)l * 512 * 512, M, 512, 512}; pg8::StaticOrder S; S.init(M, 512, G, c);
                pg8::EpiGlu E{(const bf16_t*)(ws + WS_YC0), (bf16_t*)(ws + WS_DYY) + (size_t)2 * M * 512};
                pg8::gemm_phase<pg8::EpiGlu, pg8::StaticOrder, true, true>(lds, g, S, E, wave_s * 64 + lane_id_v()); }
            } else if (k == 4) { if (GM & 4) {
                { pg8::Gemm g{(const bf16_t*)(ws + WS_DYY), (const bf16_t*)(ws + WS_WBR) + (size_t)l * 3072 * 512, 3 * M, 3072, 512, 0, 0}; pg8::BranchOrder S{G, c};
                  pg8::EpiMerge E{(const bf16_t*)(ws + WS_GT), (float*)(ws + WS_XA), H};
                  pg8::gemm_phase<pg8::EpiMerge, pg8::BranchOrder, true, true>(lds, g, S, E, wave_s * 64 + lane_id_v()); }
                { pg8::Gemm g{(const bf16_t*)(ws + WS_DYY), (const bf16_t*)(ws + WS_WBR) + (size_t)l * 3072 * 512, 3 * M, 3072, 128, 512, 512}; pg8::SplitOrder S{G, c, 4, 3};
                  pg8::EpiPart E{(float*)(ws + WS_Q), (const bf16_t*)(ws + WS_GT), 4};
                  pg8::gemm_phase<pg8::EpiPart, pg8::SplitOrder, true, true>(lds, g, S, E, wave_s * 64 + lane_id_v()); } }
            } else if (k == 5) { if (GM & 8) {
                { pg8::Gemm g{H, (const bf16_t*)(ws + WS_WOUT) + (size_t)l * 1024 * 1024, MP, 1024, 1024, 0, 0}; pg8::StaticOrder S; S.init(MP, 1024, G, c);
                  pg8::EpiRes E{xp, rep ? (float*)(ws + WS_XA) : X, MOD + l * 6144 + 2048};
                  pg8::gemm_phase<pg8::EpiRes, pg8::StaticOrder, true, true>(lds, g, S, E, wave_s * 64 + lane_id_v()); }
                for (int j = c; j < 64; j += G) { const int ks = j & 7, pmr = j >> 5; const float* Pm = (const float*)(ws + WS_Q);
                    for (int e2 = wave_s * 64 + lane_id_v(); e2 < 256 * 32; e2 += 512) { const int rs = pmr * 256 + (e2 >> 5), c4 = ks * 128 + (e2 & 31) * 4; f32x4 s = {0.f, 0.f, 0.f, 0.f};
#pragma unroll
                        for (int p = 0; p < 12; ++p) s += *(const f32x4*)(Pm + ((size_t)p * 512 + rs) * 1024 + c4);
                        st_bf4(H + (size_t)(MP + rs) * 1024 + c4, s); } }
                asm volatile("s_waitcnt vmcnt(0)" ::: "memory"); __syncthreads();
                { pg8::Gemm g{H, (const bf16_t*)(ws + WS_WOUT) + (size_t)l * 1024 * 1024, M, 1024, 128, 1024, 1024}; pg8::SplitOrder S{G, c, 8, 1};
                  pg8::EpiPart E{(float*)(ws + WS_YC0), nullptr, 8};
                  pg8::gemm_phase<pg8::EpiPart, pg8::SplitOrder, true, true>(lds, g, S, E, wave_s * 64 + lane_id_v()); } }
            } else if (k == 6) norm_phase(X, xs, a->in[10] + l * 1024, MOD + l * 6144 + 3072, 1024, H, (wave_s * 64 + lane_id_v()), (const float*)(ws + WS_YC0), 8, MOD + l * 6144 + 2048, X);
            else if (k == 7) { if (GM & 16) {
                pg8::Gemm g{H, (const bf16_t*)(ws + WS_WFI) + (size_t)l * 2 * DFF * 1024, M, 2 * DFF, 1024}; pg8::StaticOrder S; S.init(M, 2 * DFF, G, c);
                pg8::EpiFfn E{(bf16_t*)(ws + WS_GT)};
                pg8::gemm_phase<pg8::EpiFfn, pg8::StaticOrder, true, true>(lds, g, S, E, wave_s * 64 + lane_id_v()); }
            } else if (GM & 32) {
                { pg8::Gemm g{(const bf16_t*)(ws + WS_GT), (const bf16_t*)(ws + WS_WFO) + (size_t)l * 1024 * DFF, MP, 1024, DFF, 0, 0}; pg8::StaticOrder S; S.init(MP, 1024, G, c);
                  pg8::EpiRes E{X, rep ? (float*)(ws + WS_XA) : X, MOD + l * 6144 + 5120};
                  pg8::gemm_phase<pg8::EpiRes, pg8::StaticOrder, true, true>(lds, g, S, E, wave_s * 64 + lane_id_v()); }
                { pg8::Gemm g{(const bf16_t*)(ws + WS_GT), (const bf16_t*)(ws + WS_WFO) + (size_t)l * 1024 * DFF, M, 1024, 128, DFF, DFF}; pg8::SplitOrder S{G, c, 22, 1};
                  pg8::EpiPart E{(float*)(ws + WS_DYY), nullptr, 22};
                  pg8::gemm_phase<pg8::EpiPart, pg8::SplitOrder, true, true>(lds, g, S, E, wave_s * 64 + lane_id_v()); }
            }
        }
        if (REPM && rep + 1 < nrep) __syncthreads();
        }
        if (ph + 1 < ph_hi) { if (SYNC2 == 1 || ph_hi > 1000) grid.sync(); else { XcdBarrier xb = xbar; asm volatile("" : "+s"(xb.x), "+s"(xb.bar));
            xcd_barrier(xb); if (SYNC2 == 2) xcd_barrier(xb); } }
    }
}

extern "C" void kernel_launch(void* const* d_in, const int* in_sizes, int n_in, void* d_out, int out_size, void* d_ws, size_t ws_size, hipStream_t stream) {
    static int grid = 0;
    if (grid == 0) {
        if (n_in != 33 || (size_t)out_size != OUT_TOTAL || ws_size < WS_END) { fprintf(stderr, "kernel_launch: unexpected shapes: n_in %d out %d ws %zu (need %zu)\n", n_in, out_size, ws_size, (size_t)WS_END); grid = -1; return; }
        int dev = 0, cus = 0, per_cu = 0;
        (void)hipGetDevice(&dev); (void)hipDeviceGetAttribute(&cus, hipDeviceAttributeMultiprocessorCount, dev);
        if (hipFuncSetAttribute((const void*)mega, hipFuncAttributeMaxDynamicSharedMemorySize, LDS_BYTES) != hipSuccess) { fprintf(stderr, "kernel_launch: hipFuncSetAttribute failed\n"); grid = -1; return; }
        if (hipOccupancyMaxActiveBlocksPerMultiprocessor(&per_cu, (const void*)mega, 512, LDS_BYTES) != hipSuccess || per_cu < 1) { fprintf(stderr, "kernel_launch: occupancy query says %d\n", per_cu); per_cu = 1; }
        (void)hipGetLastError();
        grid = cus * 1;
        if (grid <= 0) grid = 256;
    }
    if (grid < 0) return;
    Args a{};
    for (int i = 0; i < 33; ++i) a.in[i] = (const float*)d_in[i];
    a.out = (float*)d_out; a.ws = (unsigned char*)d_ws;
    for (int j = 0; j < 8; ++j) a.rfix[j] = (unsigned long long)ldexpl(powl(500000.0L, -(long double)j / 8.0L) / (2.0L * 3.14159265358979323846264338327950288L), 64);
#if MK_MULTI
    for (int ph = 0; ph < NPHASE; ++ph) { a.ph_lo = ph; a.ph_hi = ph + 1; hipLaunchKernelGGL(mega, dim3(grid), dim3(512), LDS_BYTES, stream, a); }
#else
    a.ph_lo = 0; a.ph_hi = NPHASE;
    if (hipMemsetAsync(d_ws, 0, 16384, stream) != hipSuccess) { fprintf(stderr, "kernel_launch: memset failed\n"); return; }
    void* args[] = {&a};
    hipError_t e = hipLaunchCooperativeKernel((const void*)mega, dim3(grid), dim3(512), args, LDS_BYTES, stream);
    if (e != hipSuccess) fprintf(stderr, "kernel_launch: cooperative launch failed: %s (grid %d)\n", hipGetErrorString(e), grid);
#endif
}
```

Baseline: 4.471 ms.

## Add counter-gated norm fusion option and retune prologue, attention and scan loops

```diff
diff --git a/kernel.hip b/kernel.hip
--- a/kernel.hip
+++ b/kernel.hip
@@ -80,8 +80,8 @@
 
 struct StaticOrder {
     int nM, nN, nwg, G, c;
-    __host__ __device__ void init(int M, int N, int G_, int c_) { nM = M / BM; nN = N / BM; nwg = nM * nN; G = G_; c = c_; }
-    __host__ __device__ bool next(int i, Unit& u) const {
+    __host__ __device__ __forceinline__ void init(int M, int N, int G_, int c_) { nM = M / BM; nN = N / BM; nwg = nM * nN; G = G_; c = c_; }
+    __host__ __device__ __forceinline__ bool next(int i, Unit& u) const {
         const long L = (long)i * G + c; if (L >= nwg) return false;
         int wgid = (int)L; { const int q = nwg / NXCD, r = nwg % NXCD, xcd = wgid % NXCD, off = wgid / NXCD; wgid = (xcd < r ? xcd * (q + 1) : r * (q + 1) + (xcd - r) * q) + off; }
         const int nig = WGM * nN, gid = wgid / nig, fm = gid * WGM, gsz = (nM - fm) < WGM ? (nM - fm) : WGM;
@@ -249,13 +249,13 @@
 
 struct BranchOrder {
     int G, c;
-    __host__ __device__ bool next(int i, Unit& u) const { const int tile = c + (i / 3) * G; if (tile >= 256) return false; const int br = i % 3; u.pm = br * 66 + (tile >> 2); u.pn = br * 4 + (tile & 3); u.k0 = 0; return true; }
+    __host__ __device__ __forceinline__ bool next(int i, Unit& u) const { const int tile = c + (i / 3) * G; if (tile >= 256) return false; const int br = i % 3; u.pm = br * 66 + (tile >> 2); u.pn = br * 4 + (tile & 3); u.k0 = 0; return true; }
     __device__ __forceinline__ void a_ready(const Unit&) const {}
     __device__ __forceinline__ void done(const Unit&) const {}
 };
 struct SplitOrder {
     int G, c, nks, nbr;
-    __host__ __device__ bool next(int i, Unit& u) const { const int j = c + i * G; if (j >= 8 * nbr * nks) return false; const int ks = j % nks, t = j / nks, br = t % nbr, tile = t / nbr;
+    __host__ __device__ __forceinline__ bool next(int i, Unit& u) const { const int j = c + i * G; if (j >= 8 * nbr * nks) return false; const int ks = j % nks, t = j / nks, br = t % nbr, tile = t / nbr;
         u.pm = br * 66 + 64 + (tile >> 2); u.pn = br * 4 + (tile & 3); u.k0 = ks * 128; return true; }
     __device__ __forceinline__ void a_ready(const Unit&) const {}
     __device__ __forceinline__ void done(const Unit&) const {}
@@ -352,7 +352,8 @@
             }
         }
         if constexpr (ALIGN_EPI) { if (wr == 0) PG8_BAR; }
-        if constexpr (!Epi::AFTER_DRAIN) { E(acc, cur, wr, wc, fr, fq); S.done(cur); }
+        if constexpr (!Epi::AFTER_DRAIN) { int ao_ = aoff; asm volatile("" : "+v"(ao_));
+            const int fr_e = (ao_ >> 6) & 15, fq_e = ((ao_ ^ ((fr_e >> 3) << 5)) >> 4) & 3; E(acc, cur, wr, wc, fr_e, fq_e); S.done(cur); }
         if (!has_next) break;
 #pragma unroll
         for (int a = 0; a < 2; ++a)
@@ -478,6 +479,9 @@
     __syncthreads();
 }
 
+#ifndef FUSE
+#define FUSE 0
+#endif
 #ifndef MIXM
 #define MIXM 0
 #endif
@@ -507,37 +511,40 @@
         *(u32x4*)(WT + (size_t)(drow0 + n) * K + k0 + 8 * c) = o; }
     asm volatile("s_waitcnt lgkmcnt(0)" ::: "memory");
 }
-#define FOLD_LD(dst, ii) do { const float* pr_ = Pw + ((size_t)g * 128 + ((k0 & 127) + 2 * (ii) + hi)) * 128 + jc * 32; _Pragma("unroll") for (int j4 = 0; j4 < 8; ++j4) dst[j4] = *(const f32x4*)(pr_ + 4 * j4); } while (0)
-#define FOLD_FMA(src, ii) do { float acc = 0.f; _Pragma("unroll") for (int j4 = 0; j4 < 8; ++j4) acc += src[j4][0] * w[4 * j4] + src[j4][1] * w[4 * j4 + 1] + src[j4][2] * w[4 * j4 + 2] + src[j4][3] * w[4 * j4 + 3]; \
-        LAS float* sp = scr + (2 * (ii) + hi) * 33 + nn; if (jc == 0) *sp = acc; else *sp += acc; } while (0)
 DI void fold_item(const float* Pw  , const float* Sc  , const float* Wa  , bf16_t* WT  , int k0, int n0, LAS float* scr, int lane) {
     const int g = k0 >> 7, nn = lane & 31, hi = lane >> 5;
     for (int jc = 0; jc < 4; ++jc) {
         float w[32];
 #pragma unroll
         for (int jj = 0; jj < 32; ++jj) { const int j = g * 128 + jc * 32 + jj; w[jj] = Sc[j] * Wa[(size_t)j * 1024 + n0 + nn]; }
-        f32x4 pa[8], pb[8];
-        FOLD_LD(pa, 0);
 #pragma unroll 1
-        for (int i = 0; i < 16; i += 2) { FOLD_LD(pb, i + 1); FOLD_FMA(pa, i); if (i + 2 < 16) FOLD_LD(pa, i + 2); FOLD_FMA(pb, i + 1); }
+        for (int i = 0; i < 32; ++i) { const float* pr = Pw + ((size_t)g * 128 + ((k0 & 127) + 2 * i + hi)) * 128 + jc * 32; float acc = 0.f;
+#pragma unroll
+            for (int j4 = 0; j4 < 8; ++j4) { const f32x4 p = *(const f32x4*)(pr + 4 * j4);
+                acc += p[0] * w[4 * j4] + p[1] * w[4 * j4 + 1] + p[2] * w[4 * j4 + 2] + p[3] * w[4 * j4 + 3]; }
+            LAS float* sp = scr + (2 * i + hi) * 33 + nn; if (jc == 0) *sp = acc; else *sp += acc; }
     }
     asm volatile("s_waitcnt lgkmcnt(0)" ::: "memory");
-    { const int c = lane & 3, n0l = lane >> 2;
-#pragma unroll
-      for (int j = 0; j < 2; ++j) { const int n = n0l + 16 * j; const LAS float* s = scr + (8 * c) * 33 + n;
-          u32x4 o; o.x = cvt_pk_bf16(s[0 * 33], s[1 * 33]); o.y = cvt_pk_bf16(s[2 * 33], s[3 * 33]); o.z = cvt_pk_bf16(s[4 * 33], s[5 * 33]); o.w = cvt_pk_bf16(s[6 * 33], s[7 * 33]);
-          *(u32x4*)(WT + (size_t)(n0 + n) * 512 + k0 + 8 * c) = o; } }
+    const int c = lane & 7;
+#pragma unroll
+    for (int j = 0; j < 4; ++j) { const int n = (lane >> 3) + 8 * j; const LAS float* s = scr + (8 * c) * 33 + n;
+        u32x4 o; o.x = cvt_pk_bf16(s[0 * 33], s[1 * 33]); o.y = cvt_pk_bf16(s[2 * 33], s[3 * 33]); o.z = cvt_pk_bf16(s[4 * 33], s[5 * 33]); o.w = cvt_pk_bf16(s[6 * 33], s[7 * 33]);
+        *(u32x4*)(WT + (size_t)(n0 + n) * 512 + k0 + 8 * c) = o; }
     asm volatile("s_waitcnt lgkmcnt(0)" ::: "memory");
 }
 DI void sincos_frac(float f  , float& c, float& s) { s = __builtin_amdgcn_sinf(f); c = __builtin_amdgcn_cosf(f); }
 
-DI void convert_layer(ArgsP a, int l, LAS float* scr, int gw, int NGW, int lane) {
+DI void prologue(ArgsP a, LAS unsigned char* lds, int tid) {
+    const int lane = tid & 63, wave = tid >> 6;
+    const int gw = blockIdx.x * 8 + wave, NGW = gridDim.x * 8;
+    const int gt = blockIdx.x * 512 + tid, NT = gridDim.x * 512;
     unsigned char* ws = a->ws;
-    constexpr int I_IN = 16 * 152, I_GLU = 8 * 16, I_BR = 8 * 32, I_OUT = 16 * 32, I_FI = 16 * 176, I_FO = 44 * 32, I_FOLD = 16 * 32;
-    constexpr int PER_L = I_IN + I_GLU + 2 * I_BR + I_OUT + I_FI + I_FO + I_FOLD;
-    for (int it = gw; it < PER_L; it += NGW) {
-        int r = it;
-        if (r < I_FOLD) { fold_item(a->in[14] + (size_t)l * 4 * 128 * 128, a->in[15] + l * 512, a->in[26] + (size_t)l * 512 * 1024, (bf16_t*)(ws + WS_WBR) + (size_t)l * 3072 * 512, (r >> 5) * 32, (r & 31) * 32, scr, lane); continue; } r -= I_FOLD;
+    LAS float* scr = (LAS float*)(lds + wave * 16384);
+    constexpr int I_IN = 16 * 152, I_GLU = 8 * 16, I_BR = 8 * 32, I_OUT = 16 * 32, I_FI = 16 * 176, I_FO = 44 * 32, I_ADA = 16 * 192, I_FOLD = 8 * 32;
+    constexpr int PER_L = I_IN + I_GLU + 2 * I_BR + I_OUT + I_FI + I_FO + I_ADA + I_FOLD;
+    for (int it = gw; it < PER_L * 4; it += NGW) {
+        const int l = it & 3; int r = it >> 2;
+        if (r < I_FOLD) { fold_item(a->in[14] + (size_t)l * 4 * 128 * 128, a->in[15] + l * 512, a->in[26] + (size_t)l * 512 * 1024, (bf16_t*)(ws + WS_WBR) + (size_t)l * 3072 * 512, (r >> 5) * 64, (r & 31) * 32, scr, lane); continue; } r -= I_FOLD;
         if (r < I_IN) { const int kb = r / 152, nb = r % 152; tr_item(a->in[13] + (size_t)l * 1024 * IN_COLS, 1024, IN_COLS, (bf16_t*)(ws + WS_WIN) + (size_t)l * IN_COLS * 1024, kb * 64, nb * 32, nb * 32, scr, lane); continue; } r -= I_IN;
         if (r < I_GLU) { const int kb = r / 16, nb = r % 16; tr_item(a->in[25] + (size_t)l * 512 * 512, 512, 512, (bf16_t*)(ws + WS_WGLU) + (size_t)l * 512 * 512, kb * 64, nb * 32, nb * 32, scr, lane); continue; } r -= I_GLU;
         if (r < I_BR) { const int kb = r / 32, nb = r % 32; tr_item(a->in[27] + (size_t)l * 512 * 1024, 512, 1024, (bf16_t*)(ws + WS_WBR) + (size_t)l * 3072 * 512, kb * 64, nb * 32, 1024 + nb * 32, scr, lane); continue; } r -= I_BR;
@@ -545,19 +552,9 @@
         if (r < I_OUT) { const int kb = r / 32, nb = r % 32; tr_item(a->in[29] + (size_t)l * 1024 * 1024, 1024, 1024, (bf16_t*)(ws + WS_WOUT) + (size_t)l * 1024 * 1024, kb * 64, nb * 32, nb * 32, scr, lane); continue; } r -= I_OUT;
         if (r < I_FI) { const int kb = r / 176, nb = r % 176; const int n0 = nb * 32, half = n0 / DFF, j = n0 - half * DFF;
             tr_item(a->in[30] + (size_t)l * 1024 * 2 * DFF, 1024, 2 * DFF, (bf16_t*)(ws + WS_WFI) + (size_t)l * 2 * DFF * 1024, kb * 64, n0, 256 * (j >> 7) + 128 * half + (j & 127), scr, lane); continue; } r -= I_FI;
-        { const int kb = r / 32, nb = r % 32; tr_item(a->in[31] + (size_t)l * DFF * 1024, DFF, 1024, (bf16_t*)(ws + WS_WFO) + (size_t)l * 1024 * DFF, kb * 64, nb * 32, nb * 32, scr, lane); }
-    }
-}
-DI void prologue(ArgsP a, LAS unsigned char* lds, int tid) {
-    const int lane = tid & 63, wave = tid >> 6;
-    const int gw = blockIdx.x * 8 + wave, NGW = gridDim.x * 8;
-    const int gt = blockIdx.x * 512 + tid, NT = gridDim.x * 512;
-    unsigned char* ws = a->ws;
-    LAS float* scr = (LAS float*)(lds + wave * 16384);
-    constexpr int I_ADA = 16 * 192;
-    for (int it = gw; it < 4 * I_ADA; it += NGW) { const int l = it & 3, r = it >> 2, kb = r / 192, nb = r % 192;
-        tr_item(a->in[11] + (size_t)l * 1024 * 6144, 1024, 6144, (bf16_t*)(ws + WS_GT), kb * 64, nb * 32, l * 6144 + nb * 32, scr, lane); }
-    for (int l = 0; l < DEPTH; ++l) convert_layer(a, l, scr, (gw + l * (NGW / 4)) % NGW, NGW, lane);
+        if (r < I_FO) { const int kb = r / 32, nb = r % 32; tr_item(a->in[31] + (size_t)l * DFF * 1024, DFF, 1024, (bf16_t*)(ws + WS_WFO) + (size_t)l * 1024 * DFF, kb * 64, nb * 32, nb * 32, scr, lane); continue; } r -= I_FO;
+        { const int kb = r / 192, nb = r % 192; tr_item(a->in[11] + (size_t)l * 1024 * 6144, 1024, 6144, (bf16_t*)(ws + WS_GT), kb * 64, nb * 32, l * 6144 + nb * 32, scr, lane); }
+    }
     { bf16_t* CA = (bf16_t*)(ws + WS_CA);
       for (int i = gt; i < 256 * 1024; i += NT) { const int r = i >> 10, c = i & 1023; float v = 0.f;
           if (r < 8) v = a->in[7][r * 1024 + c]; else if (r < NBAT) v = a->in[8][(r - 8) * 1024 + c];
@@ -607,39 +604,53 @@
           *(f32x4*)(a->out + OFF_PS + ((size_t)lb * 15 + j) * 512 + c4 * 4) = *(const f32x4*)(a->in[4] + ((size_t)lb * 15 + j + 4) * 512 + c4 * 4); } }
 }
 
-DI void norm_phase(const float* xp, const float* xs, const float* gvec, const float* MODL  , int sc_off, bf16_t* H, int tid,
-                   const float* P, int nparts, const float* pgate, float* X) {
+#define NA_PARAMS const float* n_xp, const float* n_xs, const float* n_gvec, const float* n_MODL, int n_sc_off, bf16_t* n_H, const float* n_P, int n_nparts, const float* n_pgate, float* n_X
+#define NA_ARGS n_xp, n_xs, n_gvec, n_MODL, n_sc_off, n_H, n_P, n_nparts, n_pgate, n_X
+DI void norm_row(NA_PARAMS, int row, int lane) {
+    const int bi = batch_of(row);
+    const float* xr = (row < MP ? n_xp : n_xs) + (size_t)row * 1024; const float* mr = n_MODL + (size_t)bi * NMOD;
+    f32x4 v[4]; float ss = 0.f;
+#pragma unroll
+    for (int j = 0; j < 4; ++j) v[j] = *(const f32x4*)(xr + 4 * lane + 256 * j);
+    if (row >= MP && n_nparts > 0) {
+        f32x4 s[4];
+#pragma unroll
+        for (int j = 0; j < 4; ++j) s[j] = (f32x4){0.f, 0.f, 0.f, 0.f};
+#pragma unroll 2
+        for (int p = 0; p < n_nparts; ++p) { const float* pr = n_P + ((size_t)p * 512 + (row - MP)) * 1024 + 4 * lane;
+#pragma unroll
+            for (int j = 0; j < 4; ++j) s[j] += *(const f32x4*)(pr + 256 * j); }
+#pragma unroll
+        for (int j = 0; j < 4; ++j) { v[j] += *(const f32x4*)(n_pgate + (size_t)bi * NMOD + 4 * lane + 256 * j) * s[j]; if (n_H) *(f32x4*)(n_X + (size_t)row * 1024 + 4 * lane + 256 * j) = v[j]; }
+    }
+#pragma unroll
+    for (int j = 0; j < 4; ++j) ss += v[j][0] * v[j][0] + v[j][1] * v[j][1] + v[j][2] * v[j][2] + v[j][3] * v[j][3];
+    const float r = rsqrtf(wave_sum(ss, lane) * (1.f / 1024.f) + 1e-6f);
+    if (n_H) {
+#pragma unroll
+        for (int j = 0; j < 4; ++j) { const int c = 4 * lane + 256 * j; const f32x4 g = *(const f32x4*)(n_gvec + c), sh = *(const f32x4*)(mr + c), sc = *(const f32x4*)(mr + n_sc_off + c);
+            st_bf4(n_H + (size_t)row * 1024 + c, v[j] * r * g * (1.f + sc) + sh); }
+    } else {
+#pragma unroll
+        for (int j = 0; j < 4; ++j) { const int c = 4 * lane + 256 * j; *(f32x4*)(n_X + (size_t)row * 1024 + c) = v[j] * r * *(const f32x4*)(n_gvec + c); }
+    }
+}
+DI void norm_phase(NA_PARAMS, int tid) {
     const int lane = tid & 63, gw = blockIdx.x * 8 + (tid >> 6), NGW = gridDim.x * 8;
-    for (int it = gw; it < M; it += NGW) {
-        const int row = it < MS ? MP + it : it - MS;
-        const int bi = batch_of(row);
-        const float* xr = (row < MP ? xp : xs) + (size_t)row * 1024; const float* mr = MODL + (size_t)bi * NMOD;
-        f32x4 v[4]; float ss = 0.f;
-#pragma unroll
-        for (int j = 0; j < 4; ++j) v[j] = *(const f32x4*)(xr + 4 * lane + 256 * j);
-        if (row >= MP && nparts > 0) {
-            f32x4 s[4];
-#pragma unroll
-            for (int j = 0; j < 4; ++j) s[j] = (f32x4){0.f, 0.f, 0.f, 0.f};
-            for (int p = 0; p < nparts; ++p) { const float* pr = P + ((size_t)p * 512 + (row - MP)) * 1024 + 4 * lane;
-#pragma unroll
-                for (int j = 0; j < 4; ++j) s[j] += *(const f32x4*)(pr + 256 * j); }
-#pragma unroll
-            for (int j = 0; j < 4; ++j) { v[j] += *(const f32x4*)(pgate + (size_t)bi * NMOD + 4 * lane + 256 * j) * s[j]; *(f32x4*)(X + (size_t)row * 1024 + 4 * lane + 256 * j) = v[j]; }
-        }
-#pragma unroll
-        for (int j = 0; j < 4; ++j) ss += v[j][0] * v[j][0] + v[j][1] * v[j][1] + v[j][2] * v[j][2] + v[j][3] * v[j][3];
-        const float r = rsqrtf(wave_sum(ss, lane) * (1.f / 1024.f) + 1e-6f);
-        if (H) {
-#pragma unroll
-            for (int j = 0; j < 4; ++j) { const int c = 4 * lane + 256 * j; const f32x4 g = *(const f32x4*)(gvec + c), sh = *(const f32x4*)(mr + c), sc = *(const f32x4*)(mr + sc_off + c);
-                st_bf4(H + (size_t)row * 1024 + c, v[j] * r * g * (1.f + sc) + sh); }
-        } else {
-#pragma unroll
-            for (int j = 0; j < 4; ++j) { const int c = 4 * lane + 256 * j; *(f32x4*)(X + (size_t)row * 1024 + c) = v[j] * r * *(const f32x4*)(gvec + c); }
-        }
-    }
-}
+    for (int it = gw; it < M; it += NGW) norm_row(NA_ARGS, it < MS ? MP + it : it - MS, lane);
+}
+DI bool panel_done(unsigned* cnt, unsigned expected, volatile LAS unsigned* flagw, int tid) {
+    asm volatile("s_waitcnt vmcnt(0)" ::: "memory"); __syncthreads();
+    if (tid == 0) { __builtin_amdgcn_fence(__ATOMIC_RELEASE, "agent"); asm volatile("s_waitcnt vmcnt(0)" ::: "memory");
+        const unsigned old = __hip_atomic_fetch_add(cnt, 1u, __ATOMIC_RELAXED, __HIP_MEMORY_SCOPE_AGENT); const bool last = (old + 1u == expected);
+        if (last) { __builtin_amdgcn_fence(__ATOMIC_ACQUIRE, "agent"); asm volatile("s_waitcnt vmcnt(0)" ::: "memory"); }
+        flagw[0] = last ? 1u : 0u; }
+    __syncthreads();
+    const bool r = flagw[0] != 0u;
+    __syncthreads();
+    return r;
+}
+DI void norm_panel(NA_PARAMS, int pm, int tid) { const int lane = tid & 63, wave = tid >> 6; for (int r = wave; r < 256; r += 8) norm_row(NA_ARGS, pm * 256 + r, lane); }
 
 template <int W>
 DI void pool_run(const float* XA, bf16_t* Dm, float* out, int l, int row0, int c4) {
@@ -783,9 +794,12 @@
         for (int rr = 0; rr < 3; ++rr) { const int j = rr * 64 + lane; if (j < 132) { const float p = __expf(ps[t * 136 + j] - mx[t]); ps[t * 136 + j] = p; sum += p; } }
         den[t] = wave_sum(sum, lane) + __expf(sink - mx[t]); }
     float o[4] = {0.f, 0.f, 0.f, 0.f};
-    for (int j = 0; j < 132; ++j) { const float v = (j < 128 ? cv + (size_t)j * 128 : nv + (size_t)(j - 128) * 128)[lane];
-#pragma unroll
-        for (int t = 0; t < 4; ++t) o[t] += ps[t * 136 + j] * v; }
+#pragma unroll 2
+    for (int j = 0; j < 132; j += 4) {
+        const float* vp = j < 128 ? cv + (size_t)j * 128 : nv + (size_t)(j - 128) * 128;
+        const float v0 = vp[lane], v1 = vp[128 + lane], v2 = vp[256 + lane], v3 = vp[384 + lane];
+#pragma unroll
+        for (int t = 0; t < 4; ++t) { const f32x4 p4 = *(const LAS f32x4*)(ps + t * 136 + j); o[t] += p4[0] * v0 + p4[1] * v1 + p4[2] * v2 + p4[3] * v3; } }
 #pragma unroll
     for (int t = 0; t < 4; ++t) YB[(size_t)(MP + b * 4 + t) * 512 + h * 64 + lane] = (bf16_t)f2bf(o[t] / den[t]);
 }
@@ -806,16 +820,14 @@
 #pragma unroll
     for (int r = 0; r < 8; ++r) {
         if (r < nruns) {
-            const int hf = r & 1, i0 = 4 * (r >> 1);
-            if (half == hf) {
-#pragma unroll
-                for (int k = 0; k < 4; ++k)
-#pragma unroll
-                    for (int st = 0; st < 2; ++st) { const float nr = K.are[st] * hre[st] - K.aim[st] * him[st] + dre[st][i0 + k]; const float ni = K.are[st] * him[st] + K.aim[st] * hre[st] + dim[st][i0 + k];
-                        hre[st] = nr; him[st] = ni; dre[st][i0 + k] = nr; dim[st][i0 + k] = ni; }
-            }
-#pragma unroll
-            for (int st = 0; st < 2; ++st) { const float pr = __shfl_xor(hre[st], 32), pi = __shfl_xor(him[st], 32); if (half != hf) { hre[st] = pr; him[st] = pi; } }
+            const int hf = r & 1, i0 = 4 * (r >> 1); const bool sel = (half == hf);
+#pragma unroll
+            for (int k = 0; k < 4; ++k)
+#pragma unroll
+                for (int st = 0; st < 2; ++st) { const float nr = K.are[st] * hre[st] - K.aim[st] * him[st] + dre[st][i0 + k]; const float ni = K.are[st] * him[st] + K.aim[st] * hre[st] + dim[st][i0 + k];
+                    hre[st] = sel ? nr : hre[st]; him[st] = sel ? ni : him[st]; dre[st][i0 + k] = sel ? nr : dre[st][i0 + k]; dim[st][i0 + k] = sel ? ni : dim[st][i0 + k]; }
+#pragma unroll
+            for (int st = 0; st < 2; ++st) { const float pr = shx(hre[st], 32, lane), pi = shx(him[st], 32, lane); hre[st] = sel ? hre[st] : pr; him[st] = sel ? him[st] : pi; }
         }
     }
     if (OUT) {
@@ -896,6 +908,32 @@
     __syncthreads();
     for (int rp = 0; rp < 1 + ((MIXM >> 3) & 1); ++rp) for (int t = gw; t < 1024; t += NGW) attn_sample_task(lds + wave * 4096, t, l, a, Q, YB, lane);
     for (int rp = 0; rp < 1 + ((MIXM >> 4) & 1); ++rp) pool_phase(a, l, XA, Dm, tid);
+}
+
+DI void attn_sample_phase(ArgsP a, LAS unsigned char* lds, int l, int c, int G, int tid) {
+    const int wave = tid >> 6, lane = tid & 63; const int first = G > 132 ? 132 : 0, nb = G - first;
+    if (c < first) return;
+    const bf16_t* Q = (const bf16_t*)(a->ws + WS_Q); bf16_t* YB = (bf16_t*)(a->ws + WS_DYY) + (size_t)M * 512;
+    for (int t = (c - first) * 8 + wave; t < 1024; t += nb * 8) attn_sample_task(lds + wave * 4096, t, l, a, Q, YB, lane);
+}
+
+DI void fused_norm(int ph, int wave_s, LAS unsigned char* lds) {
+    ArgsP a = (ArgsP)__builtin_amdgcn_kernarg_segment_ptr(); asm volatile("" : "+s"(a));
+    int G = gridDim.x, c = blockIdx.x; asm volatile("" : "+s"(G), "+s"(c));
+    unsigned char* ws = a->ws; float* X = a->out; float* MOD = (float*)(ws + WS_MOD); bf16_t* H = (bf16_t*)(ws + WS_H);
+    const int l = (ph - 2) / 9, k = (ph - 2) % 9;
+    unsigned* cnt = (unsigned*)(ws + 16384) + ph * 66; volatile LAS unsigned* flagw = (volatile LAS unsigned*)(lds + 135168 + 64); pg8::Unit u;
+    if (k == 5) {
+        const float* xs = l == 0 ? a->in[1] - (size_t)MP * 1024 : X;
+#define NA2 X, xs, a->in[10] + l * 1024, MOD + l * 6144 + 3072, 1024, H, (const float*)(ws + WS_YC0), 8, MOD + l * 6144 + 2048, X
+        { pg8::StaticOrder S; S.init(MP, 1024, G, c); for (int i = 0; S.next(i, u); ++i) if (panel_done(cnt + u.pm, 4u, flagw, (wave_s * 64 + lane_id_v()))) norm_panel(NA2, u.pm, (wave_s * 64 + lane_id_v())); }
+        { pg8::SplitOrder S{G, c, 8, 1}; for (int i = 0; S.next(i, u); ++i) if (panel_done(cnt + u.pm, 32u, flagw, (wave_s * 64 + lane_id_v()))) norm_panel(NA2, u.pm, (wave_s * 64 + lane_id_v())); }
+    } else {
+        const bool fin = (l == DEPTH - 1); const int ln = fin ? 0 : l + 1;
+#define NA1 X, X, fin ? a->in[32] : a->in[9] + ln * 1024, MOD + ln * 6144, 1024, fin ? (bf16_t*)nullptr : H, (const float*)(ws + WS_DYY), 22, MOD + l * 6144 + 5120, X
+        { pg8::StaticOrder S; S.init(MP, 1024, G, c); for (int i = 0; S.next(i, u); ++i) if (panel_done(cnt + u.pm, 4u, flagw, (wave_s * 64 + lane_id_v()))) norm_panel(NA1, u.pm, (wave_s * 64 + lane_id_v())); }
+        { pg8::SplitOrder S{G, c, 22, 1}; for (int i = 0; S.next(i, u); ++i) if (panel_done(cnt + u.pm, 88u, flagw, (wave_s * 64 + lane_id_v()))) norm_panel(NA1, u.pm, (wave_s * 64 + lane_id_v())); }
+    }
 }
 
 __global__ void __launch_bounds__(512, 2) mega(Args a_unused) {
@@ -912,6 +950,7 @@
         const int kk9 = (ph - 2) % 9;
         const int cls = ph == 0 ? 0 : ph == 1 ? 1 : ph == NPHASE - 1 ? 10 : (kk9 == 0 || kk9 == 6) ? 2 : kk9 == 1 ? 3 : kk9 == 2 ? 4 : kk9 == 3 ? 5 : kk9 == 4 ? 6 : kk9 == 5 ? 7 : kk9 == 7 ? 8 : 9;
         const int nrep = 1 + ((REPM >> cls) & 1);
+        if (FUSE && ((ph >= 2 && ph < NPHASE - 1 && (kk9 == 6 || (kk9 == 0 && ph > 2))) || ph == NPHASE - 1)) continue;
         for (int rep = 0; rep < nrep; ++rep) {
         ArgsP a = (ArgsP)__builtin_amdgcn_kernarg_segment_ptr(); asm volatile("" : "+s"(a));
         int G = gridDim.x, c = blockIdx.x; asm volatile("" : "+s"(G), "+s"(c));
@@ -924,11 +963,11 @@
             pg8::Gemm g{(const bf16_t*)(ws + WS_CA), (const bf16_t*)(ws + WS_GT), 256, NMOD, 1024}; pg8::StaticOrder S; S.init(256, NMOD, G, c);
             pg8::EpiMod E{MOD, a->in[12]};
             pg8::gemm_phase<pg8::EpiMod, pg8::StaticOrder, true, true>(lds, g, S, E, wave_s * 64 + lane_id_v()); }
-        } else if (ph == NPHASE - 1) norm_phase(X, X, a->in[32], MOD, 0, nullptr, (wave_s * 64 + lane_id_v()), (const float*)(ws + WS_DYY), 22, MOD + 3 * 6144 + 5120, X);
+        } else if (ph == NPHASE - 1) { if (!FUSE) norm_phase(X, X, a->in[32], MOD, 0, nullptr, (const float*)(ws + WS_DYY), 22, MOD + 3 * 6144 + 5120, X, (wave_s * 64 + lane_id_v())); }
         else {
             const int l = (ph - 2) / 9, k = (ph - 2) % 9;
             const float* xp = l == 0 ? a->in[0] : X; const float* xs = l == 0 ? a->in[1] - (size_t)MP * 1024 : X;
-            if (k == 0) norm_phase(xp, xs, a->in[9] + l * 1024, MOD + l * 6144, 1024, H, (wave_s * 64 + lane_id_v()), (const float*)(ws + WS_DYY), l == 0 ? 0 : 22, MOD + (l - 1) * 6144 + 5120, X);
+            if (k == 0) { if (l == 0 || !FUSE) { norm_phase(xp, xs, a->in[9] + l * 1024, MOD + l * 6144, 1024, H, (const float*)(ws + WS_DYY), l == 0 ? 0 : 22, MOD + (l > 0 ? l - 1 : 0) * 6144 + 5120, X, (wave_s * 64 + lane_id_v())); } }
             else if (k == 1) { if (GM & 1) {
                 pg8::Gemm g{H, (const bf16_t*)(ws + WS_WIN) + (size_t)l * IN_COLS * 1024, M, IN_COLS, 1024}; pg8::StaticOrder S; S.init(M, IN_COLS, G, c);
                 pg8::EpiIn E{(float*)(ws + WS_XA), (float*)(ws + WS_U), (bf16_t*)(ws + WS_Q), (bf16_t*)(ws + WS_K), (bf16_t*)(ws + WS_V), (bf16_t*)(ws + WS_GT),
@@ -958,8 +997,9 @@
                 asm volatile("s_waitcnt vmcnt(0)" ::: "memory"); __syncthreads();
                 { pg8::Gemm g{H, (const bf16_t*)(ws + WS_WOUT) + (size_t)l * 1024 * 1024, M, 1024, 128, 1024, 1024}; pg8::SplitOrder S{G, c, 8, 1};
                   pg8::EpiPart E{(float*)(ws + WS_YC0), nullptr, 8};
-                  pg8::gemm_phase<pg8::EpiPart, pg8::SplitOrder, true, true>(lds, g, S, E, wave_s * 64 + lane_id_v()); } }
-            } else if (k == 6) norm_phase(X, xs, a->in[10] + l * 1024, MOD + l * 6144 + 3072, 1024, H, (wave_s * 64 + lane_id_v()), (const float*)(ws + WS_YC0), 8, MOD + l * 6144 + 2048, X);
+                  pg8::gemm_phase<pg8::EpiPart, pg8::SplitOrder, true, true>(lds, g, S, E, wave_s * 64 + lane_id_v()); }
+                if (FUSE) fused_norm(ph, wave_s, lds); }
+            } else if (k == 6) { if (!FUSE) norm_phase(X, xs, a->in[10] + l * 1024, MOD + l * 6144 + 3072, 1024, H, (const float*)(ws + WS_YC0), 8, MOD + l * 6144 + 2048, X, (wave_s * 64 + lane_id_v())); }
             else if (k == 7) { if (GM & 16) {
                 pg8::Gemm g{H, (const bf16_t*)(ws + WS_WFI) + (size_t)l * 2 * DFF * 1024, M, 2 * DFF, 1024}; pg8::StaticOrder S; S.init(M, 2 * DFF, G, c);
                 pg8::EpiFfn E{(bf16_t*)(ws + WS_GT)};
@@ -971,11 +1011,12 @@
                 { pg8::Gemm g{(const bf16_t*)(ws + WS_GT), (const bf16_t*)(ws + WS_WFO) + (size_t)l * 1024 * DFF, M, 1024, 128, DFF, DFF}; pg8::SplitOrder S{G, c, 22, 1};
                   pg8::EpiPart E{(float*)(ws + WS_DYY), nullptr, 22};
                   pg8::gemm_phase<pg8::EpiPart, pg8::SplitOrder, true, true>(lds, g, S, E, wave_s * 64 + lane_id_v()); }
+                if (FUSE) fused_norm(ph, wave_s, lds);
             }
         }
         if (REPM && rep + 1 < nrep) __syncthreads();
         }
-        if (ph + 1 < ph_hi) { if (SYNC2 == 1 || ph_hi > 1000) grid.sync(); else { XcdBarrier xb = xbar; asm volatile("" : "+s"(xb.x), "+s"(xb.bar));
+        if (ph + 1 < ph_hi && !(FUSE && ph == NPHASE - 2)) { if (SYNC2 == 1 || ph_hi > 1000) grid.sync(); else { XcdBarrier xb = xbar; asm volatile("" : "+s"(xb.x), "+s"(xb.bar));
             xcd_barrier(xb); if (SYNC2 == 2) xcd_barrier(xb); } }
     }
 }
@@ -1001,7 +1042,7 @@
     for (int ph = 0; ph < NPHASE; ++ph) { a.ph_lo = ph; a.ph_hi = ph + 1; hipLaunchKernelGGL(mega, dim3(grid), dim3(512), LDS_BYTES, stream, a); }
 #else
     a.ph_lo = 0; a.ph_hi = NPHASE;
-    if (hipMemsetAsync(d_ws, 0, 16384, stream) != hipSuccess) { fprintf(stderr, "kernel_launch: memset failed\n"); return; }
+    if (hipMemsetAsync(d_ws, 0, 65536, stream) != hipSuccess) { fprintf(stderr, "kernel_launch: memset failed\n"); return; }
     void* args[] = {&a};
     hipError_t e = hipLaunchCooperativeKernel((const void*)mega, dim3(grid), dim3(512), args, LDS_BYTES, stream);
     if (e != hipSuccess) fprintf(stderr, "kernel_launch: cooperative launch failed: %s (grid %d)\n", hipGetErrorString(e), grid);
```

After: 4.470 ms. No clear change (-0.0%).
